# Kernel tuning notes

Hardware: AMD Instinct MI355X
Metric: run time of the kernel (lower is better)

Reference implementation:

```python
"""One inference step of a hybrid diffusion / flow-matching backbone (4 interleaved layers).

Layer i uses token mixer (i mod 4). The mixers are 0 = multi-scale pooling, 1 = grouped-query attention
with QK-norm and 2-D axial rotary positions, 2 = differential attention, and 3 = windowed GQA
(+-128 tokens) with a learned per-head sink logit. Every layer is followed by a gated ConvFFN.
Every sub-layer is pre-RMSNorm plus adaLN modulation (shift, scale, gate) from SiLU(cond). Context
tokens use the learned vector c_ctx as cond, and latent tokens use the per-request c.

Context tokens form an un-noised prefix of the same trunk. They read only context tokens. Latent
tokens attend in one softmax to their latent keys (all of them, or their band) plus all context keys.
Pooling and the FFN convolution treat context and latent as separate sequences.

Inputs:
  x_prompt      (BATCH, SEQ, D_MODEL)          context tokens of group (i)
  x_sample      (DEC_BATCH, DEC_SEQ, D_MODEL)  noisy latent tokens of group (ii), grid width GRID_W
  cache_gqa_k / cache_gqa_v  (DEC_BATCH, N_GQA, PAST_LEN, N_KV, HEAD_DIM)
  cache_diff_k  (DEC_BATCH, N_DIFF, PAST_LEN, DIFF_HEADS, 2, HEAD_DIM)
  cache_diff_v  (DEC_BATCH, N_DIFF, PAST_LEN, DIFF_HEADS, 2*HEAD_DIM)
  cache_win_k / cache_win_v  (DEC_BATCH, N_WIN, PAST_LEN, N_KV, HEAD_DIM)
  c             (DEC_BATCH, D_MODEL)  conditioning of the denoising requests
  c_ctx         (D_MODEL,)            learned conditioning vector of context tokens
  followed by the weights.
Output tuple (y_prompt, y_sample, gqa_k, gqa_v, diff_k, diff_v, win_k, win_v):
  y_prompt (BATCH, SEQ, D_MODEL), y_sample (DEC_BATCH, DEC_SEQ, D_MODEL).
  The remaining six arrays are the context keys/values of group (i), with leading dim BATCH and
  PAST_LEN replaced by SEQ, in the same layouts as the cache_* inputs.
"""
import math
import jax, jax.numpy as jnp
from jax import lax

D_MODEL = 1024
BATCH = 16
SEQ = 256
DEPTH = 4
DEC_BATCH = 2
DEC_SEQ = 1024
PAST_LEN = 256

GRID_W = 64
N_MIXERS = 4
HEAD_DIM = 64
N_HEADS = D_MODEL // HEAD_DIM
N_KV = N_HEADS // 4
GQA_GROUP = N_HEADS // N_KV
DIFF_HEADS = D_MODEL // (2 * HEAD_DIM)
POOL_WINDOWS = (2, 4, 8, 16)
POOL_GROUPS = len(POOL_WINDOWS)
POOL_CH = D_MODEL // POOL_GROUPS
WINDOW = 128
Q_BLOCK = 128
D_FF = ((8 * D_MODEL // 3 + 127) // 128) * 128
CONV_W = 3
ROPE_THETA = 10000.0
EPS = 1e-6
NEG = -1e30
N_POOL = (DEPTH + 3) // 4
N_GQA = (DEPTH + 2) // 4
N_DIFF = (DEPTH + 1) // 4
N_WIN = DEPTH // 4


F32 = jnp.float32


def rmsnorm(x, g):
    xf = x.astype(F32)
    y = xf * lax.rsqrt(jnp.mean(xf * xf, axis=-1, keepdims=True) + EPS)
    return (y * g.astype(F32)).astype(x.dtype)


def modulation(cvec, w_mod, b_mod):
    m = jax.nn.silu(cvec) @ w_mod + b_mod
    return jnp.split(m, 6, axis=-1)


def modulate(h, shift, scale):
    return h * (1 + scale) + shift


def rope_tables(S):
    rows = S // GRID_W
    row = jnp.repeat(jnp.arange(rows), GRID_W).astype(F32)
    col = jnp.tile(jnp.arange(GRID_W), rows).astype(F32)
    half = HEAD_DIM // 2
    inv = ROPE_THETA ** (-jnp.arange(0, half, 2, dtype=F32) / half)
    ang = jnp.stack([row[:, None] * inv, col[:, None] * inv], axis=1)
    return jnp.cos(ang), jnp.sin(ang)


def apply_rope(x, cos, sin):
    shp = x.shape
    xa = x.astype(F32).reshape(shp[:-1] + (2, 2, HEAD_DIM // 4))
    x1, x2 = xa[..., 0, :], xa[..., 1, :]
    bshape = (shp[1],) + (1,) * (x.ndim - 3) + (2, HEAD_DIM // 4)
    cs, sn = cos.reshape(bshape), sin.reshape(bshape)
    out = jnp.stack([x1 * cs - x2 * sn, x2 * cs + x1 * sn], axis=-2)
    return out.reshape(shp).astype(x.dtype)


def pool_mix(h, w_pool, scale):
    B, S, D = h.shape
    hf = h.astype(F32)
    cs = jnp.concatenate([jnp.zeros((B, 1, D), F32), jnp.cumsum(hf, axis=1)], axis=1)
    t = jnp.arange(S)
    outs = []
    for g, w in enumerate(POOL_WINDOWS):
        lo = jnp.clip(t - w // 2, 0, S)
        hi = jnp.clip(t - w // 2 + w, 0, S)
        sl = slice(g * POOL_CH, (g + 1) * POOL_CH)
        csg = cs[:, :, sl]
        cnt = (hi - lo).astype(F32)[None, :, None]
        pooled = (csg[:, hi] - csg[:, lo]) / cnt - hf[:, :, sl]
        outs.append(pooled.astype(h.dtype) @ w_pool[g])
    return jnp.concatenate(outs, axis=-1) * scale


def conv_ffn(h, w_in, conv_w, conv_b, w_out):
    u = h @ w_in
    up = jnp.pad(u, ((0, 0), (1, 1), (0, 0)))
    uc = up[:, :-2] * conv_w[0] + up[:, 1:-1] * conv_w[1] + up[:, 2:] * conv_w[2] + conv_b
    a, b = jnp.split(uc, 2, axis=-1)
    return (jax.nn.silu(a) * b) @ w_out


def gqa_proj(h, w_qkv, qn, kn):
    B, S, _ = h.shape
    qkv = h @ w_qkv
    nq, nk = N_HEADS * HEAD_DIM, N_KV * HEAD_DIM
    q = qkv[..., :nq].reshape(B, S, N_HEADS, HEAD_DIM)
    k = qkv[..., nq:nq + nk].reshape(B, S, N_KV, HEAD_DIM)
    v = qkv[..., nq + nk:].reshape(B, S, N_KV, HEAD_DIM)
    return rmsnorm(q, qn), rmsnorm(k, kn), v


def gqa_attend(q, k, v, sink=None):
    B, S, H, Dh = q.shape
    nb = S // Q_BLOCK
    qb = q.reshape(B, nb, Q_BLOCK, N_KV, GQA_GROUP, Dh).transpose(1, 0, 2, 3, 4, 5)
    scale = Dh ** -0.5

    def one(qblk):
        s = jnp.einsum('bqkgd,blkd->bkgql', qblk, k).astype(F32) * scale
        if sink is not None:
            col = jnp.broadcast_to(sink.astype(F32).reshape(1, N_KV, GQA_GROUP, 1, 1), s.shape[:-1] + (1,))
            p = jax.nn.softmax(jnp.concatenate([s, col], axis=-1), axis=-1)[..., :-1]
        else:
            p = jax.nn.softmax(s, axis=-1)
        return jnp.einsum('bkgql,blkd->bqkgd', p.astype(v.dtype), v)

    o = lax.map(one, qb)
    return o.transpose(1, 0, 2, 3, 4, 5).reshape(B, S, H * Dh)


def window_attend(q, k_lat, v_lat, k_ctx, v_ctx, sink):
    B, S, H, Dh = q.shape
    nb = S // Q_BLOCK
    scale = Dh ** -0.5

    def band(a):
        ap = jnp.pad(a, ((0, 0), (WINDOW, WINDOW), (0, 0), (0, 0)))
        ab = ap.reshape(B, nb + 2, Q_BLOCK, N_KV, Dh)
        return jnp.concatenate([ab[:, :-2], ab[:, 1:-1], ab[:, 2:]], axis=2)

    kw, vw = band(k_lat), band(v_lat)
    qb = q.reshape(B, nb, Q_BLOCK, N_KV, GQA_GROUP, Dh)
    s_loc = jnp.einsum('bnqkgd,bnlkd->bnkgql', qb, kw).astype(F32) * scale
    s_ctx = jnp.einsum('bnqkgd,blkd->bnkgql', qb, k_ctx).astype(F32) * scale
    qi = jnp.arange(Q_BLOCK)[:, None]
    kj = jnp.arange(3 * Q_BLOCK)[None, :]
    kpos = jnp.arange(nb)[:, None, None] * Q_BLOCK - Q_BLOCK + kj
    valid = (jnp.abs(kj - Q_BLOCK - qi) <= WINDOW)[None] & (kpos >= 0) & (kpos < S)
    s_loc = jnp.where(valid[None, :, None, None], s_loc, NEG)
    col = jnp.broadcast_to(sink.astype(F32).reshape(1, 1, N_KV, GQA_GROUP, 1, 1), s_loc.shape[:-1] + (1,))
    p = jax.nn.softmax(jnp.concatenate([s_loc, s_ctx, col], axis=-1), axis=-1)
    nl = 3 * Q_BLOCK
    p_loc = p[..., :nl].astype(v_lat.dtype)
    p_ctx = p[..., nl:-1].astype(v_lat.dtype)
    o = jnp.einsum('bnkgql,bnlkd->bnqkgd', p_loc, vw) + jnp.einsum('bnkgql,blkd->bnqkgd', p_ctx, v_ctx)
    return o.reshape(B, S, H * Dh)


def diff_proj(h, w_qkv, qn, kn):
    B, S, _ = h.shape
    qkv = h @ w_qkv
    q = qkv[..., :D_MODEL].reshape(B, S, DIFF_HEADS, 2, HEAD_DIM)
    k = qkv[..., D_MODEL:2 * D_MODEL].reshape(B, S, DIFF_HEADS, 2, HEAD_DIM)
    v = qkv[..., 2 * D_MODEL:].reshape(B, S, DIFF_HEADS, 2 * HEAD_DIM)
    return rmsnorm(q, qn), rmsnorm(k, kn), v


def diff_attend(q, k, v, lam):
    B, S, H, _, Dh = q.shape
    nb = S // Q_BLOCK
    qb = q.reshape(B, nb, Q_BLOCK, H, 2, Dh).transpose(1, 0, 2, 3, 4, 5)
    scale = Dh ** -0.5

    def one(qblk):
        s = jnp.einsum('bqhcd,blhcd->bhcql', qblk, k).astype(F32) * scale
        p = jax.nn.softmax(s, axis=-1)
        pd = p[:, :, 0] - lam * p[:, :, 1]
        return jnp.einsum('bhql,blhe->bqhe', pd.astype(v.dtype), v)

    o = lax.map(one, qb)
    return o.transpose(1, 0, 2, 3, 4).reshape(B, S, H, 2 * Dh)


def diff_lambda(lq1, lk1, lq2, lk2, lambda_init):
    return (jnp.exp(jnp.sum(lq1.astype(F32) * lk1.astype(F32)))
            - jnp.exp(jnp.sum(lq2.astype(F32) * lk2.astype(F32))) + lambda_init)


def diff_out(o, sub_g, lambda_init, w_o):
    B, S = o.shape[:2]
    o = rmsnorm(o, sub_g) * (1.0 - lambda_init)
    return o.reshape(B, S, D_MODEL) @ w_o


def setup_inputs(seed: int = 0) -> dict:
    key = jax.random.key(seed)
    ks = iter(jax.random.split(key, 64))
    nrm = lambda shape, s=1.0: jax.random.normal(next(ks), shape, F32) * s
    D, F = D_MODEL, D_FF
    return {
        "x_prompt": nrm((BATCH, SEQ, D)),
        "x_sample": nrm((DEC_BATCH, DEC_SEQ, D)),
        "cache_gqa_k": nrm((DEC_BATCH, N_GQA, PAST_LEN, N_KV, HEAD_DIM)),
        "cache_gqa_v": nrm((DEC_BATCH, N_GQA, PAST_LEN, N_KV, HEAD_DIM)),
        "cache_diff_k": nrm((DEC_BATCH, N_DIFF, PAST_LEN, DIFF_HEADS, 2, HEAD_DIM)),
        "cache_diff_v": nrm((DEC_BATCH, N_DIFF, PAST_LEN, DIFF_HEADS, 2 * HEAD_DIM)),
        "cache_win_k": nrm((DEC_BATCH, N_WIN, PAST_LEN, N_KV, HEAD_DIM)),
        "cache_win_v": nrm((DEC_BATCH, N_WIN, PAST_LEN, N_KV, HEAD_DIM)),
        "c": nrm((DEC_BATCH, D)),
        "c_ctx": nrm((D,)),
        "norm1_g": 1.0 + nrm((DEPTH, D), 0.05),
        "norm2_g": 1.0 + nrm((DEPTH, D), 0.05),
        "w_mod": nrm((DEPTH, D, 6 * D), 0.5 * D ** -0.5),
        "b_mod": nrm((DEPTH, 6 * D), 0.02),
        "ffn_w_in": nrm((DEPTH, D, 2 * F), D ** -0.5),
        "ffn_conv_w": nrm((DEPTH, CONV_W, 2 * F), CONV_W ** -0.5),
        "ffn_conv_b": nrm((DEPTH, 2 * F), 0.02),
        "ffn_w_out": nrm((DEPTH, F, D), F ** -0.5),
        "pool_w": nrm((N_POOL, POOL_GROUPS, POOL_CH, POOL_CH), POOL_CH ** -0.5),
        "pool_scale": 1.0 + nrm((N_POOL, D), 0.1),
        "gqa_w_qkv": nrm((N_GQA, D, (N_HEADS + 2 * N_KV) * HEAD_DIM), D ** -0.5),
        "gqa_q_norm": 1.0 + nrm((N_GQA, HEAD_DIM), 0.05),
        "gqa_k_norm": 1.0 + nrm((N_GQA, HEAD_DIM), 0.05),
        "gqa_w_o": nrm((N_GQA, N_HEADS * HEAD_DIM, D), (N_HEADS * HEAD_DIM) ** -0.5),
        "diff_w_qkv": nrm((N_DIFF, D, 3 * D), D ** -0.5),
        "diff_q_norm": 1.0 + nrm((N_DIFF, HEAD_DIM), 0.05),
        "diff_k_norm": 1.0 + nrm((N_DIFF, HEAD_DIM), 0.05),
        "diff_lambda_q1": nrm((N_DIFF, HEAD_DIM), 0.1),
        "diff_lambda_k1": nrm((N_DIFF, HEAD_DIM), 0.1),
        "diff_lambda_q2": nrm((N_DIFF, HEAD_DIM), 0.1),
        "diff_lambda_k2": nrm((N_DIFF, HEAD_DIM), 0.1),
        "diff_sub_norm": 1.0 + nrm((N_DIFF, 2 * HEAD_DIM), 0.05),
        "diff_w_o": nrm((N_DIFF, D, D), D ** -0.5),
        "win_w_qkv": nrm((N_WIN, D, (N_HEADS + 2 * N_KV) * HEAD_DIM), D ** -0.5),
        "win_q_norm": 1.0 + nrm((N_WIN, HEAD_DIM), 0.05),
        "win_k_norm": 1.0 + nrm((N_WIN, HEAD_DIM), 0.05),
        "win_sink": nrm((N_WIN, N_HEADS), 0.5),
        "win_w_o": nrm((N_WIN, N_HEADS * HEAD_DIM, D), (N_HEADS * HEAD_DIM) ** -0.5),
    }


def reference(x_prompt, x_sample, cache_gqa_k, cache_gqa_v, cache_diff_k, cache_diff_v,
              cache_win_k, cache_win_v, c, c_ctx, norm1_g, norm2_g, w_mod, b_mod,
              ffn_w_in, ffn_conv_w, ffn_conv_b, ffn_w_out, pool_w, pool_scale,
              gqa_w_qkv, gqa_q_norm, gqa_k_norm, gqa_w_o,
              diff_w_qkv, diff_q_norm, diff_k_norm, diff_lambda_q1, diff_lambda_k1,
              diff_lambda_q2, diff_lambda_k2, diff_sub_norm, diff_w_o,
              win_w_qkv, win_q_norm, win_k_norm, win_sink, win_w_o):
    xp, xs = x_prompt, x_sample
    cos, sin = rope_tables(xs.shape[1])
    gk, gv, dk, dv, wk, wv = [], [], [], [], [], []
    for i in range(DEPTH):
        m, j = i % N_MIXERS, i // N_MIXERS
        p_sh1, p_sc1, p_g1, p_sh2, p_sc2, p_g2 = modulation(c_ctx, w_mod[i], b_mod[i])
        s_sh1, s_sc1, s_g1, s_sh2, s_sc2, s_g2 = [t[:, None, :] for t in modulation(c, w_mod[i], b_mod[i])]
        hp = modulate(rmsnorm(xp, norm1_g[i]), p_sh1, p_sc1)
        hs = modulate(rmsnorm(xs, norm1_g[i]), s_sh1, s_sc1)
        if m == 0:
            op = pool_mix(hp, pool_w[j], pool_scale[j])
            os_ = pool_mix(hs, pool_w[j], pool_scale[j])
        elif m == 1:
            q, k, v = gqa_proj(hp, gqa_w_qkv[j], gqa_q_norm[j], gqa_k_norm[j])
            gk.append(k); gv.append(v)
            op = gqa_attend(q, k, v) @ gqa_w_o[j]
            q, k, v = gqa_proj(hs, gqa_w_qkv[j], gqa_q_norm[j], gqa_k_norm[j])
            q, k = apply_rope(q, cos, sin), apply_rope(k, cos, sin)
            k_all = jnp.concatenate([cache_gqa_k[:, j], k], axis=1)
            v_all = jnp.concatenate([cache_gqa_v[:, j], v], axis=1)
            os_ = gqa_attend(q, k_all, v_all) @ gqa_w_o[j]
        elif m == 2:
            lam_init = 0.8 - 0.6 * math.exp(-0.3 * i)
            lam = diff_lambda(diff_lambda_q1[j], diff_lambda_k1[j], diff_lambda_q2[j], diff_lambda_k2[j], lam_init)
            q, k, v = diff_proj(hp, diff_w_qkv[j], diff_q_norm[j], diff_k_norm[j])
            dk.append(k); dv.append(v)
            op = diff_out(diff_attend(q, k, v, lam), diff_sub_norm[j], lam_init, diff_w_o[j])
            q, k, v = diff_proj(hs, diff_w_qkv[j], diff_q_norm[j], diff_k_norm[j])
            q, k = apply_rope(q, cos, sin), apply_rope(k, cos, sin)
            k_all = jnp.concatenate([cache_diff_k[:, j], k], axis=1)
            v_all = jnp.concatenate([cache_diff_v[:, j], v], axis=1)
            os_ = diff_out(diff_attend(q, k_all, v_all, lam), diff_sub_norm[j], lam_init, diff_w_o[j])
        else:
            q, k, v = gqa_proj(hp, win_w_qkv[j], win_q_norm[j], win_k_norm[j])
            wk.append(k); wv.append(v)
            op = gqa_attend(q, k, v, win_sink[j]) @ win_w_o[j]
            q, k, v = gqa_proj(hs, win_w_qkv[j], win_q_norm[j], win_k_norm[j])
            q, k = apply_rope(q, cos, sin), apply_rope(k, cos, sin)
            os_ = window_attend(q, k, v, cache_win_k[:, j], cache_win_v[:, j], win_sink[j]) @ win_w_o[j]
        xp = xp + p_g1 * op
        xs = xs + s_g1 * os_
        hp = modulate(rmsnorm(xp, norm2_g[i]), p_sh2, p_sc2)
        hs = modulate(rmsnorm(xs, norm2_g[i]), s_sh2, s_sc2)
        xp = xp + p_g2 * conv_ffn(hp, ffn_w_in[i], ffn_conv_w[i], ffn_conv_b[i], ffn_w_out[i])
        xs = xs + s_g2 * conv_ffn(hs, ffn_w_in[i], ffn_conv_w[i], ffn_conv_b[i], ffn_w_out[i])
    new_gqa_k = jnp.stack(gk, axis=1)
    new_gqa_v = jnp.stack(gv, axis=1)
    new_diff_k = jnp.stack(dk, axis=1)
    new_diff_v = jnp.stack(dv, axis=1)
    new_win_k = jnp.stack(wk, axis=1)
    new_win_v = jnp.stack(wv, axis=1)
    return (xp, xs, new_gqa_k, new_gqa_v, new_diff_k, new_diff_v, new_win_k, new_win_v)
```

## Files before the change

### kernel.hip

```cpp
#ifndef HOST_EMU
#include <hip/hip_runtime.h>
#include <hip/hip_cooperative_groups.h>
#include <cstdio>
#include <cstdint>
#include <cmath>
namespace cg = cooperative_groups;
#endif

#ifndef CFG_BATCH
#define CFG_BATCH 16
#endif
#ifndef FUSE_CONV
#define FUSE_CONV 1
#endif
#ifndef CFG_DFF
#define CFG_DFF 2816
#endif

namespace cfg {
constexpr int D = 1024, BATCH = CFG_BATCH, SEQ = 256, DEC_BATCH = 2, DEC_SEQ = 1024, PAST = 256;
constexpr int TCTX = BATCH * SEQ, TLAT = DEC_BATCH * DEC_SEQ, T = TCTX + TLAT;
constexpr int DFF = CFG_DFF, DFF2 = 2 * DFF;
constexpr int NCOND = 3, MODW = 6 * D;
constexpr float EPS = 1e-6f;
}
using namespace cfg;

typedef unsigned short bf16_t;
#ifdef HOST_EMU
static inline float bf2f(bf16_t v) { unsigned u = (unsigned)v << 16; float f; memcpy(&f, &u, 4); return f; }
static inline bf16_t f2bf(float f) { unsigned u; memcpy(&u, &f, 4); return (bf16_t)((u + 0x7fffu + ((u >> 16) & 1u)) >> 16); }
#else
__device__ __forceinline__ float bf2f(bf16_t v) { return __uint_as_float((unsigned)v << 16); }
__device__ __forceinline__ bf16_t f2bf(float f) { unsigned u = __float_as_uint(f); return (bf16_t)((u + 0x7fffu + ((u >> 16) & 1u)) >> 16); }
#endif

__device__ __forceinline__ int tok_cond(int t) { return t < TCTX ? 0 : 1 + (t - TCTX) / DEC_SEQ; }
__device__ __forceinline__ void tok_seq(int t, int& s0, int& L) {
  if (t < TCTX) { s0 = (t / SEQ) * SEQ; L = SEQ; } else { s0 = TCTX + ((t - TCTX) / DEC_SEQ) * DEC_SEQ; L = DEC_SEQ; }
}
__device__ __forceinline__ float silu_f(float x) { return x / (1.0f + expf(-x)); }

#ifdef HOST_EMU
static inline long opaque_tid() { return (long)blockIdx.x * blockDim.x + threadIdx.x; }
#else
__device__ __forceinline__ long opaque_tid() { int t = (int)(blockIdx.x * blockDim.x + threadIdx.x); asm volatile("" : "+v"(t)); return (long)t; }
#endif
#define GRID_STRIDE(idx, total) \
  for (long idx = opaque_tid(), _gs = (long)gridDim.x * blockDim.x; idx < (long)(total); idx += _gs)

__device__ void nk_copy_x(const float* xp, const float* xs, float* X) {
  GRID_STRIDE(i, (long)T * D) X[i] = i < (long)TCTX * D ? xp[i] : xs[i - (long)TCTX * D];
}

__device__ void nk_mod(const float* c, const float* c_ctx, const float* w_mod, const float* b_mod, float* MOD, int nlayer) {
  GRID_STRIDE(i, (long)nlayer * NCOND * MODW) {
    const int n = (int)(i % MODW), cd = (int)((i / MODW) % NCOND), l = (int)(i / ((long)MODW * NCOND));
    const float* cv = cd == 0 ? c_ctx : c + (cd - 1) * D;
    const float* w = w_mod + (long)l * D * MODW + n;
    float acc = 0.f;
    for (int k = 0; k < D; ++k) acc += silu_f(cv[k]) * w[(long)k * MODW];
    MOD[i] = acc + b_mod[(long)l * MODW + n];
  }
}

__device__ void nk_rope_table(float* ROPE) {
  GRID_STRIDE(i, (long)DEC_SEQ * 32) {
    const int pos = (int)(i / 32), a = (int)((i / 16) % 2), f = (int)(i % 16);
    const float inv = powf(10000.0f, -(float)(2 * f) / 32.0f), ang = (a == 0 ? (float)(pos / 64) : (float)(pos % 64)) * inv;
    ROPE[2 * i] = cosf(ang); ROPE[2 * i + 1] = sinf(ang);
  }
}

__device__ void nk_wt(const float* W, int K, int N, bf16_t* WT) {
  GRID_STRIDE(i, (long)K * N) { const int n = (int)(i / K), k = (int)(i % K); WT[i] = f2bf(W[(long)k * N + n]); }
}

__device__ void nk_rstd(const float* X, float* RSTD) {
  GRID_STRIDE(t, T) {
    const float* x = X + t * D; float ss = 0.f;
    for (int d = 0; d < D; ++d) ss += x[d] * x[d];
    RSTD[t] = 1.0f / sqrtf(ss / (float)D + EPS);
  }
}

__device__ void nk_normmod(const float* X, const float* RSTD, const float* g, const float* MODl, int sh_chunk, int sc_chunk, bf16_t* Hb) {
  GRID_STRIDE(i, (long)T * D) {
    const int t = (int)(i / D), d = (int)(i % D); const float* m = MODl + (long)tok_cond(t) * MODW;
    Hb[i] = f2bf(X[i] * RSTD[t] * g[d] * (1.0f + m[sc_chunk * D + d]) + m[sh_chunk * D + d]);
  }
}

__device__ void nk_gemm_bf(const bf16_t* A, int lda, const bf16_t* Bt, int ldb, bf16_t* C, int ldc, int M, int N, int K) {
  GRID_STRIDE(i, (long)M * N) {
    const int t = (int)(i / N), n = (int)(i % N); const bf16_t* a = A + (long)t * lda; const bf16_t* b = Bt + (long)n * ldb;
    float acc = 0.f;
    for (int k = 0; k < K; ++k) acc += bf2f(a[k]) * bf2f(b[k]);
    C[(long)t * ldc + n] = f2bf(acc);
  }
}

__device__ void nk_gemm_res(const bf16_t* A, int lda, int a_pn_step, const bf16_t* Bt, int ldb, float* X, int M, int N, int K,
                            const float* MODl, int gate_chunk, const float* colscale) {
  GRID_STRIDE(i, (long)M * N) {
    const int t = (int)(i / N), n = (int)(i % N); const bf16_t* a = A + (long)t * lda + (n / 256) * a_pn_step; const bf16_t* b = Bt + (long)n * ldb;
    float acc = 0.f;
    for (int k = 0; k < K; ++k) acc += bf2f(a[k]) * bf2f(b[k]);
    if (colscale) acc *= colscale[n];
    X[(long)t * D + n] += MODl[(long)tok_cond(t) * MODW + gate_chunk * D + n] * acc;
  }
}

__device__ void nk_pool(const bf16_t* Hb, bf16_t* PDb) {
  GRID_STRIDE(i, (long)T * D) {
    const int t = (int)(i / D), d = (int)(i % D), g = d / 256, w = 2 << g; int s0, L; tok_seq(t, s0, L);
    const int pos = t - s0; int lo = pos - w / 2, hi = pos - w / 2 + w; lo = lo < 0 ? 0 : lo; hi = hi > L ? L : hi;
    float s = 0.f;
    for (int j = lo; j < hi; ++j) s += bf2f(Hb[(long)(s0 + j) * D + d]);
    PDb[i] = f2bf(s / (float)(hi - lo) - bf2f(Hb[i]));
  }
}

__device__ void nk_qknorm_rope(bf16_t* QKV, int ld, int nq, int nk, int kcol0, const float* qn, const float* kn, float* kout) {
  GRID_STRIDE(i, (long)T * (nq + nk)) {
    const int t = (int)(i / (nq + nk)), s = (int)(i % (nq + nk));
    bf16_t* v = QKV + (long)t * ld + (s < nq ? s * 64 : kcol0 + (s - nq) * 64); const float* w = s < nq ? qn : kn;
    float ss = 0.f;
    for (int d = 0; d < 64; ++d) ss += bf2f(v[d]) * bf2f(v[d]);
    const float r = 1.0f / sqrtf(ss / 64.0f + EPS);
    if (t < TCTX) {
      for (int d = 0; d < 64; ++d) { const float y = bf2f(v[d]) * r * w[d]; v[d] = f2bf(y); if (s >= nq) kout[(long)t * (nk * 64) + (s - nq) * 64 + d] = y; }
    } else {
      const int pos = (t - TCTX) % DEC_SEQ; const float prow = (float)(pos / 64), pcol = (float)(pos % 64);
      for (int a = 0; a < 2; ++a)
        for (int f = 0; f < 16; ++f) {
          const float inv = powf(10000.0f, -(float)(2 * f) / 32.0f), ang = (a == 0 ? prow : pcol) * inv, cs = cosf(ang), sn = sinf(ang);
          const int i1 = a * 32 + f, i2 = a * 32 + 16 + f; const float x1 = bf2f(v[i1]) * r * w[i1], x2 = bf2f(v[i2]) * r * w[i2];
          v[i1] = f2bf(x1 * cs - x2 * sn); v[i2] = f2bf(x2 * cs + x1 * sn);
        }
    }
  }
}

__device__ void nk_copy_cols_f(const bf16_t* S, int ld, int col0, int width, int rows, float* out) {
  GRID_STRIDE(i, (long)rows * width) { const int t = (int)(i / width), j = (int)(i % width); out[i] = bf2f(S[(long)t * ld + col0 + j]); }
}

__device__ __forceinline__ float dot64_bb(const bf16_t* a, const bf16_t* b) {
  float s = 0.f;
  for (int d = 0; d < 64; ++d) s += bf2f(a[d]) * bf2f(b[d]);
  return s;
}
__device__ __forceinline__ float dot64_bf(const bf16_t* a, const float* b) {
  float s = 0.f;
  for (int d = 0; d < 64; ++d) s += bf2f(a[d]) * bf2f(f2bf(b[d]));
  return s;
}

template <int MODE>
__device__ void nk_attn(const bf16_t* QKV, int ld, int kcol0, int vcol0, const float* ck, const float* cv, int cld,
                        const float* sink, const float* lq1, const float* lk1, const float* lq2, const float* lk2, float lam_init, bf16_t* O) {
  GRID_STRIDE(i, (long)T * 64) {
    const int t = (int)(i / 64), r = (int)(i % 64); const bool lat = t >= TCTX; int s0, L; tok_seq(t, s0, L);
    const int b = lat ? (t - TCTX) / DEC_SEQ : 0, ncache = lat ? PAST : 0;
    int jlo = 0, jhi = L - 1;
    if (MODE == 1 && lat) { const int pos = t - s0; jlo = pos - 128 < 0 ? 0 : pos - 128; jhi = pos + 128 > L - 1 ? L - 1 : pos + 128; }
    if (MODE != 2) {
      const int h = r / 4, ch = r % 4, koff = (h / 4) * 64, voff = (h / 4) * 64 + ch * 16; const bf16_t* q = QKV + (long)t * ld + h * 64;
      float m = -3.0e38f;
      for (int p = 0; p < ncache; ++p) m = fmaxf(m, dot64_bf(q, ck + (long)(b * PAST + p) * cld + koff) * 0.125f);
      for (int j = jlo; j <= jhi; ++j) m = fmaxf(m, dot64_bb(q, QKV + (long)(s0 + j) * ld + kcol0 + koff) * 0.125f);
      if (MODE == 1) m = fmaxf(m, sink[h]);
      float sum = 0.f, o[16];
#pragma unroll
      for (int e = 0; e < 16; ++e) o[e] = 0.f;
      for (int p = 0; p < ncache; ++p) {
        const float pr = expf(dot64_bf(q, ck + (long)(b * PAST + p) * cld + koff) * 0.125f - m); sum += pr; const float* v = cv + (long)(b * PAST + p) * cld + voff;
#pragma unroll
        for (int e = 0; e < 16; ++e) o[e] += pr * v[e];
      }
      for (int j = jlo; j <= jhi; ++j) {
        const float pr = expf(dot64_bb(q, QKV + (long)(s0 + j) * ld + kcol0 + koff) * 0.125f - m); sum += pr; const bf16_t* v = QKV + (long)(s0 + j) * ld + vcol0 + voff;
#pragma unroll
        for (int e = 0; e < 16; ++e) o[e] += pr * bf2f(v[e]);
      }
      if (MODE == 1) sum += expf(sink[h] - m);
#pragma unroll
      for (int e = 0; e < 16; ++e) O[(long)t * D + h * 64 + ch * 16 + e] = f2bf(o[e] / sum);
    } else {
      float d1 = 0.f, d2 = 0.f;
      for (int d = 0; d < 64; ++d) { d1 += lq1[d] * lk1[d]; d2 += lq2[d] * lk2[d]; }
      const float lam = expf(d1) - expf(d2) + lam_init;
      const int hd = r / 8, ch = r % 8, voff = hd * 128 + ch * 16; float res[16];
#pragma unroll
      for (int e = 0; e < 16; ++e) res[e] = 0.f;
      for (int c = 0; c < 2; ++c) {
        const int koff = hd * 128 + c * 64; const bf16_t* q = QKV + (long)t * ld + koff;
        float m = -3.0e38f;
        for (int p = 0; p < ncache; ++p) m = fmaxf(m, dot64_bf(q, ck + (long)(b * PAST + p) * cld + koff) * 0.125f);
        for (int j = jlo; j <= jhi; ++j) m = fmaxf(m, dot64_bb(q, QKV + (long)(s0 + j) * ld + kcol0 + koff) * 0.125f);
        float sum = 0.f, o[16];
#pragma unroll
        for (int e = 0; e < 16; ++e) o[e] = 0.f;
        for (int p = 0; p < ncache; ++p) {
          const float pr = expf(dot64_bf(q, ck + (long)(b * PAST + p) * cld + koff) * 0.125f - m); sum += pr; const float* v = cv + (long)(b * PAST + p) * cld + voff;
#pragma unroll
          for (int e = 0; e < 16; ++e) o[e] += pr * v[e];
        }
        for (int j = jlo; j <= jhi; ++j) {
          const float pr = expf(dot64_bb(q, QKV + (long)(s0 + j) * ld + kcol0 + koff) * 0.125f - m); sum += pr; const bf16_t* v = QKV + (long)(s0 + j) * ld + vcol0 + voff;
#pragma unroll
          for (int e = 0; e < 16; ++e) o[e] += pr * bf2f(v[e]);
        }
        const float f = (c == 0 ? 1.0f : -lam) / sum;
#pragma unroll
        for (int e = 0; e < 16; ++e) res[e] += f * o[e];
      }
#pragma unroll
      for (int e = 0; e < 16; ++e) O[(long)t * D + voff + e] = f2bf(res[e]);
    }
  }
}

__device__ void nk_subnorm(bf16_t* O, const float* sub_g, float factor) {
  GRID_STRIDE(i, (long)T * 8) {
    bf16_t* o = O + i * 128; float ss = 0.f;
    for (int e = 0; e < 128; ++e) ss += bf2f(o[e]) * bf2f(o[e]);
    const float r = factor / sqrtf(ss / 128.0f + EPS);
    for (int e = 0; e < 128; ++e) o[e] = f2bf(bf2f(o[e]) * r * sub_g[e]);
  }
}

__device__ void nk_convgate(const bf16_t* U, const float* cw, const float* cb, bf16_t* G) {
  GRID_STRIDE(i, (long)T * DFF) {
    const int t = (int)(i / DFF), f = (int)(i % DFF); int s0, L; tok_seq(t, s0, L); const int pos = t - s0; float uc[2];
#pragma unroll
    for (int hf = 0; hf < 2; ++hf) {
      const int col = hf * DFF + f; const bf16_t* u = U + (long)t * DFF2 + col;
      float a = bf2f(u[0]) * cw[DFF2 + col] + cb[col];
      if (pos > 0) a += bf2f(u[-DFF2]) * cw[col];
      if (pos < L - 1) a += bf2f(u[DFF2]) * cw[2 * DFF2 + col];
      uc[hf] = a;
    }
    G[i] = f2bf(silu_f(uc[0]) * uc[1]);
  }
}

#ifndef HOST_EMU
#ifndef USE_ENGINE
#define USE_ENGINE 1
#endif
namespace pg8 {
#define PG8_LAS __attribute__((address_space(3)))
typedef unsigned short bf16_t;
typedef short bf16x8 __attribute__((ext_vector_type(8)));
typedef float f32x4 __attribute__((ext_vector_type(4)));
typedef unsigned u32x4 __attribute__((ext_vector_type(4)));
typedef unsigned u32x2v __attribute__((ext_vector_type(2)));
constexpr int BM = 256, BK = 64, HALF = 128, HTB = HALF * BK * 2  , STAGE_BYTES = 8 * HTB, NXCD = 8, WGM = 8;

__host__ __device__ __forceinline__ int lds_byte(int r, int c) { const int st = (r >> 4) * 2 + (c >> 5), rr = r & 15, cc = c & 31, ob = rr * 64 + cc * 2; return st * 1024 + (ob ^ (((ob >> 9) & 1) << 5)); }
__host__ __device__ __forceinline__ void stage_rc(int b, int& R, int& C) { const int st = b / 1024, sb = b % 1024, swz = sb ^ (((sb >> 9) & 1) << 5); R = (st >> 1) * 16 + swz / 64; C = (st & 1) * 32 + (swz % 64) / 2; }
__host__ __device__ __forceinline__ int perm32(int rho) { const int n = rho >> 4, i = rho & 15; return 8 * (i >> 2) + 4 * n + (i & 3); }

struct Unit { int pm, pn, kh; };
struct Gemm { const bf16_t* A; const bf16_t* Bt; int M, N, K, lda, ldb, a_pn_step, ksplit; };

struct StaticOrder {
    int nM, nN, nwg, G, c, ks;
    __host__ __device__ void init(int M, int N, int G_, int c_, int ks_ = 1) { nM = M / BM; nN = (N / BM) * ks_; nwg = nM * nN; G = G_; c = c_; ks = ks_; }
    __host__ __device__ bool next(int i, Unit& u) const {
        const long L = (long)i * G + c; if (L >= nwg) return false;
        int wgid = (int)L; { const int q = nwg / NXCD, r = nwg % NXCD, xcd = wgid % NXCD, off = wgid / NXCD; wgid = (xcd < r ? xcd * (q + 1) : r * (q + 1) + (xcd - r) * q) + off; }
        const int nig = WGM * nN, gid = wgid / nig, fm = gid * WGM, gsz = (nM - fm) < WGM ? (nM - fm) : WGM;
        u.pm = fm + ((wgid % nig) % gsz); const int pv = (wgid % nig) / gsz; u.kh = pv % ks; u.pn = pv / ks; return true;
    }
    __device__ __forceinline__ void a_ready(const Unit&) const {}
    __device__ __forceinline__ void done(const Unit&) const {}
};

__device__ __forceinline__ unsigned cvt_pk_bf16(float lo, float hi) { unsigned r; asm volatile("v_cvt_pk_bf16_f32 %0, %1, %2" : "=v"(r) : "v"(lo), "v"(hi)); return r; }
typedef float f32x2 __attribute__((ext_vector_type(2)));
__device__ __forceinline__ f32x2 gelu_pk(f32x2 v) {
    const f32x2 av = __builtin_elementwise_abs(v), d = av * 0.2316418882f + 1.0f;
    f32x2 t; t.x = __builtin_amdgcn_rcpf(d.x); t.y = __builtin_amdgcn_rcpf(d.y);
    f32x2 q = t * 0.5307027145f + (-0.7265760135f); q = q * t + 0.7107068705f; q = q * t + (-0.142248368f); q = q * t + 0.127414796f; q = q * t;
    const f32x2 s = (v * v) * (-0.72134752044f);
    f32x2 e; e.x = __builtin_amdgcn_exp2f(s.x); e.y = __builtin_amdgcn_exp2f(s.y);
    const f32x2 m = v * (q * e), r = v - m;
    f32x2 o; o.x = v.x < 0.f ? m.x : r.x; o.y = v.y < 0.f ? m.y : r.y; return o;
}

template <int ACT  > struct EpiBf16 {
    static constexpr bool PERM = true, AFTER_DRAIN = false; static_assert(ACT == 0 || ACT == 1, "EpiBf16: ACT is 0 (none) or 1 (gelu_pk)");
    bf16_t* O; int ldc; const float* bias; int split_cols; size_t split_stride; float scale0;
    __device__ __forceinline__ void operator()(const f32x4 (&acc)[2][2][4][2], const Unit& u, int wr, int wc, int fr, int fq) const {
        const int row0 = u.pm * BM + wr * 64 + fr; int colt = u.pn * BM; bf16_t* base = O;
        float sc = 1.f; if (split_cols) { const int t = colt / split_cols; base += (size_t)t * split_stride; colt -= t * split_cols; if (t == 0) sc = scale0; }
        const int col0 = colt + wc * 32 + 8 * fq, bcol0 = u.pn * BM + wc * 32 + 8 * fq;
        f32x4 bv[2][2];
#pragma unroll
        for (int bj = 0; bj < 2; ++bj)
#pragma unroll
            for (int n = 0; n < 2; ++n) bv[bj][n] = bias ? *(const f32x4*)(bias + bcol0 + bj * HALF + 4 * n) : (f32x4){0.f, 0.f, 0.f, 0.f};
#pragma unroll
        for (int ai = 0; ai < 2; ++ai)
#pragma unroll
            for (int m = 0; m < 4; ++m) { bf16_t* rowp = base + (size_t)(row0 + ai * HALF + m * 16) * ldc + col0;
#pragma unroll
                for (int bj = 0; bj < 2; ++bj) { f32x4 v0 = acc[ai][bj][m][0] + bv[bj][0], v1 = acc[ai][bj][m][1] + bv[bj][1];
                    if (ACT == 1) { f32x2 a = gelu_pk((f32x2){v0[0], v0[1]}), b = gelu_pk((f32x2){v0[2], v0[3]}), c = gelu_pk((f32x2){v1[0], v1[1]}), d = gelu_pk((f32x2){v1[2], v1[3]});
                        v0 = (f32x4){a.x, a.y, b.x, b.y}; v1 = (f32x4){c.x, c.y, d.x, d.y}; }
                    v0 = v0 * sc; v1 = v1 * sc; u32x4 w; w.x = cvt_pk_bf16(v0[0], v0[1]); w.y = cvt_pk_bf16(v0[2], v0[3]); w.z = cvt_pk_bf16(v1[0], v1[1]); w.w = cvt_pk_bf16(v1[2], v1[3]);
                    *(u32x4*)(rowp + bj * HALF) = w; } }
    }
};

struct EpiRes {
    static constexpr bool PERM = false, AFTER_DRAIN = false;
    float* X; const float* Xin_c; const float* Xin_l; const float* MODl; int gate_chunk; const float* colscale; const float* pend; float* slab;
    __device__ __forceinline__ void operator()(const f32x4 (&acc)[2][2][4][2], const Unit& u, int wr, int wc, int fr, int fq) const {
        const int row0 = u.pm * BM + wr * 64 + fr, col0 = u.pn * BM + wc * 32 + 4 * fq;
        const int trow = u.pm * BM; const int cond = trow < TCTX ? 0 : 1 + (trow - TCTX) / DEC_SEQ;
        const float* gate = MODl + (size_t)cond * MODW + gate_chunk * D;
        f32x4 gv[2][2];
#pragma unroll
        for (int bj = 0; bj < 2; ++bj)
#pragma unroll
            for (int n = 0; n < 2; ++n) { gv[bj][n] = *(const f32x4*)(gate + col0 + bj * HALF + n * 16); if (colscale) gv[bj][n] = gv[bj][n] * *(const f32x4*)(colscale + col0 + bj * HALF + n * 16); }
        if (u.kh == 0) {
#pragma unroll
          for (int ai = 0; ai < 2; ++ai)
#pragma unroll
            for (int m = 0; m < 4; ++m) { const size_t off = (size_t)(row0 + ai * HALF + m * 16) * D + col0;
#pragma unroll
                for (int bj = 0; bj < 2; ++bj)
#pragma unroll
                    for (int n = 0; n < 2; ++n) { f32x4* p = (f32x4*)(X + off + bj * HALF + n * 16); f32x4 v = *(const f32x4*)((trow < TCTX ? Xin_c : Xin_l) + off + bj * HALF + n * 16) + gv[bj][n] * acc[ai][bj][m][n];
                        if (pend) v = v + *(const f32x4*)(pend + off + bj * HALF + n * 16);
                        *p = v; }
                asm volatile("" ::: "memory"); }
        } else {
#pragma unroll
          for (int ai = 0; ai < 2; ++ai)
#pragma unroll
            for (int m = 0; m < 4; ++m) { const size_t off = (size_t)(row0 + ai * HALF + m * 16) * D + col0;
#pragma unroll
                for (int bj = 0; bj < 2; ++bj)
#pragma unroll
                    for (int n = 0; n < 2; ++n) *(f32x4*)(slab + off + bj * HALF + n * 16) = gv[bj][n] * acc[ai][bj][m][n]; }
        }
    }
};

struct EpiConv {
    static constexpr bool PERM = true, AFTER_DRAIN = false;
    bf16_t* G; const float* cw; const float* cb; float* edgebuf; PG8_LAS unsigned* E;
    __device__ __forceinline__ static unsigned perm(unsigned v, int src4) { return (unsigned)__builtin_amdgcn_ds_bpermute(src4, (int)v); }
    __device__ __forceinline__ static float lo(unsigned u) { return __uint_as_float(u << 16); }
    __device__ __forceinline__ static float hi(unsigned u) { return __uint_as_float(u & 0xffff0000u); }
    __device__ __forceinline__ void operator()(const f32x4 (&acc)[2][2][4][2], const Unit& u, int wr, int wc, int fr_in, int fq_in) const {
        int fr = fr_in, fq = fq_in; asm volatile("" : "+v"(fr), "+v"(fq));
        const int lane = fq * 16 + fr, srcP4 = ((lane & 48) | ((fr + 15) & 15)) << 2, srcN4 = ((lane & 48) | ((fr + 1) & 15)) << 2;
        const int lc = wc * 32 + 8 * fq;
        unsigned pk[2][2][4][4];
#pragma unroll
        for (int ai = 0; ai < 2; ++ai)
#pragma unroll
          for (int bj = 0; bj < 2; ++bj)
#pragma unroll
            for (int m = 0; m < 4; ++m)
#pragma unroll
              for (int n = 0; n < 2; ++n) { const f32x4 v = acc[ai][bj][m][n]; pk[ai][bj][m][2 * n] = cvt_pk_bf16(v[0], v[1]); pk[ai][bj][m][2 * n + 1] = cvt_pk_bf16(v[2], v[3]); }
        if (fr == 0 || fr == 15) { const int which = fr == 0 ? 0 : 1;
#pragma unroll
          for (int ai = 0; ai < 2; ++ai)
#pragma unroll
            for (int bj = 0; bj < 2; ++bj) { u32x4 w;
              if (fr == 0) { w.x = pk[ai][bj][0][0]; w.y = pk[ai][bj][0][1]; w.z = pk[ai][bj][0][2]; w.w = pk[ai][bj][0][3]; } else { w.x = pk[ai][bj][3][0]; w.y = pk[ai][bj][3][1]; w.z = pk[ai][bj][3][2]; w.w = pk[ai][bj][3][3]; }
              *(PG8_LAS u32x4*)(E + (((ai * 2 + wr) * 2 + which) * 2 + bj) * 64 + (lc >> 1)) = w; } }
        if (u.pm * BM >= TCTX) { const bool top = (wr == 0 && fr < 2), bot = (wr == 1 && fr >= 14);
          if (top || bot) { const int r4 = top ? fr : fr - 12; float* eb = edgebuf + ((size_t)((u.pm - TCTX / BM) * (DFF / 128) + u.pn) * 4 + r4) * 256 + lc;
#pragma unroll
            for (int bj = 0; bj < 2; ++bj) { unsigned q0, q1, q2, q3;
              if (top) { q0 = pk[0][bj][0][0]; q1 = pk[0][bj][0][1]; q2 = pk[0][bj][0][2]; q3 = pk[0][bj][0][3]; } else { q0 = pk[1][bj][3][0]; q1 = pk[1][bj][3][1]; q2 = pk[1][bj][3][2]; q3 = pk[1][bj][3][3]; }
              *(f32x4*)(eb + bj * 128) = (f32x4){lo(q0), hi(q0), lo(q1), hi(q1)}; *(f32x4*)(eb + bj * 128 + 4) = (f32x4){lo(q2), hi(q2), lo(q3), hi(q3)}; } } }
        asm volatile("s_waitcnt lgkmcnt(0)" ::: "memory"); __builtin_amdgcn_s_barrier(); asm volatile("" ::: "memory");
        const int gcol = u.pn * 128 + lc;
#pragma unroll
        for (int ai = 0; ai < 2; ++ai) {
          float ca[4][8];
#pragma unroll
          for (int bj = 0; bj < 2; ++bj) {
            const int col = bj * DFF + gcol;
            float w0[8], w1[8], w2[8], bb[8];
#pragma unroll
            for (int e = 0; e < 8; e += 4) { const f32x4 a0 = *(const f32x4*)(cw + col + e), a1 = *(const f32x4*)(cw + DFF2 + col + e), a2 = *(const f32x4*)(cw + 2 * DFF2 + col + e), a3 = *(const f32x4*)(cb + col + e);
#pragma unroll
              for (int q = 0; q < 4; ++q) { w0[e + q] = a0[q]; w1[e + q] = a1[q]; w2[e + q] = a2[q]; bb[e + q] = a3[q]; } }
            u32x4 eP = (u32x4){0u, 0u, 0u, 0u}, eN = (u32x4){0u, 0u, 0u, 0u};
            if (wr == 1) eP = *(const PG8_LAS u32x4*)(E + (((ai * 2 + 0) * 2 + 1) * 2 + bj) * 64 + (lc >> 1));
            else if (ai == 1) eP = *(const PG8_LAS u32x4*)(E + (((0 * 2 + 1) * 2 + 1) * 2 + bj) * 64 + (lc >> 1));
            if (wr == 0) eN = *(const PG8_LAS u32x4*)(E + (((ai * 2 + 1) * 2 + 0) * 2 + bj) * 64 + (lc >> 1));
            else if (ai == 0) eN = *(const PG8_LAS u32x4*)(E + (((1 * 2 + 0) * 2 + 0) * 2 + bj) * 64 + (lc >> 1));
            unsigned spm1[4] = {eP.x, eP.y, eP.z, eP.w}, sn0[4];
#pragma unroll
            for (int h = 0; h < 4; ++h) sn0[h] = perm(pk[ai][bj][0][h], srcN4);
#pragma unroll
            for (int m = 0; m < 4; ++m) {
              unsigned sp[4], sn1[4] = {eN.x, eN.y, eN.z, eN.w};
#pragma unroll
              for (int h = 0; h < 4; ++h) { sp[h] = perm(pk[ai][bj][m][h], srcP4); if (m < 3) sn1[h] = perm(pk[ai][bj][m < 3 ? m + 1 : 3][h], srcN4); }
#pragma unroll
              for (int h = 0; h < 4; ++h) {
                const unsigned pv = fr == 0 ? spm1[h] : sp[h], nx = fr == 15 ? sn1[h] : sn0[h], cu = pk[ai][bj][m][h];
                const float c0 = lo(cu) * w1[2 * h] + bb[2 * h] + lo(pv) * w0[2 * h] + lo(nx) * w2[2 * h];
                const float c1 = hi(cu) * w1[2 * h + 1] + bb[2 * h + 1] + hi(pv) * w0[2 * h + 1] + hi(nx) * w2[2 * h + 1];
                if (bj == 0) { ca[m][2 * h] = c0; ca[m][2 * h + 1] = c1; }
                else { ca[m][2 * h] = ca[m][2 * h] / (1.0f + __expf(-ca[m][2 * h])) * c0; ca[m][2 * h + 1] = ca[m][2 * h + 1] / (1.0f + __expf(-ca[m][2 * h + 1])) * c1; }
                spm1[h] = sp[h]; sn0[h] = sn1[h];
              }
              if (bj == 1) { u32x4 w; w.x = cvt_pk_bf16(ca[m][0], ca[m][1]); w.y = cvt_pk_bf16(ca[m][2], ca[m][3]); w.z = cvt_pk_bf16(ca[m][4], ca[m][5]); w.w = cvt_pk_bf16(ca[m][6], ca[m][7]);
                *(u32x4*)(G + (size_t)(u.pm * BM + ai * HALF + wr * 64 + m * 16 + fr) * DFF + gcol) = w; }
            }
            asm volatile("" ::: "memory");
          }
        }
    }
};

template <class Epi, class Sched, bool ALIGN_EPI = false, bool SP2 = false>
__device__ __forceinline__ void gemm_phase(PG8_LAS unsigned char* lds, const Gemm g, const Sched& S, const Epi& E) {
    int tid_ = threadIdx.x; asm volatile("" : "+v"(tid_));
    const int tid = tid_, wid = __builtin_amdgcn_readfirstlane(tid >> 6), lane = tid & 63, wr = wid >> 2, wc = wid & 3, fr = lane & 15, fq = lane >> 4;
    const int K = g.K / g.ksplit, nt = K / BK;
    unsigned voffA[2], voffB[2];
#pragma unroll
    for (int i = 0; i < 2; ++i) { int R, C; stage_rc(tid * 16 + i * 8192, R, C); const int Rb = Epi::PERM ? ((R & ~31) + perm32(R & 31)) : R;
        voffA[i] = (unsigned)(R * g.lda + C) * 2u; voffB[i] = (unsigned)(Rb * g.ldb + C) * 2u; }
    const size_t kstep = (size_t)(BK * 2);
    const size_t hstepA = (size_t)HALF * g.lda * 2, hstepB = (size_t)HALF * g.ldb * 2;
    const size_t tstepA = 2 * hstepA, tstepB = 2 * hstepB, pnstepA = (size_t)g.a_pn_step * 2, khstep = (size_t)K * 2;
    const unsigned ldsw = (unsigned)wid * 1024u;
    const int aoff = lds_byte(wr * 64 + fr, fq * 8), boff = lds_byte(wc * 32 + fr, fq * 8);
#define PG8_SA(b, h) (((b) * 2 + (h)) * HTB)
#define PG8_SB(b, h) ((4 + (b) * 2 + (h)) * HTB)
#define PG8_STAGE(bufoff, gbase, voff) do { _Pragma("unroll") for (int _i = 0; _i < 2; ++_i) \
        __builtin_amdgcn_global_load_lds((const unsigned*)((const char*)(gbase) + (voff)[_i]), (PG8_LAS unsigned*)(lds + (bufoff) + ldsw + _i * 8192), 16, 0, 0); } while (0)
#define PG8_LDA(dst, b, h) do { _Pragma("unroll") for (int m = 0; m < 4; ++m) _Pragma("unroll") for (int k = 0; k < 2; ++k) dst[m][k] = *(const PG8_LAS bf16x8*)(lds + PG8_SA(b, h) + aoff + m * 2048 + k * 1024); } while (0)
#define PG8_LDB(dst, b, h) do { _Pragma("unroll") for (int n = 0; n < 2; ++n) _Pragma("unroll") for (int k = 0; k < 2; ++k) dst[n][k] = *(const PG8_LAS bf16x8*)(lds + PG8_SB(b, h) + boff + n * 2048 + k * 1024); } while (0)
#define PG8_MMA(ai, bj, At, Bt) do { __builtin_amdgcn_s_setprio(1); _Pragma("unroll") for (int m = 0; m < 4; ++m) _Pragma("unroll") for (int n = 0; n < 2; ++n) _Pragma("unroll") for (int k = 0; k < 2; ++k) \
        acc[ai][bj][m][n] = __builtin_amdgcn_mfma_f32_16x16x32_bf16(Bt[n][k], At[m][k], acc[ai][bj][m][n], 0, 0, 0); __builtin_amdgcn_s_setprio(0); } while (0)
#define PG8_WAIT_V(n) asm volatile("s_waitcnt vmcnt(" #n ")" ::: "memory")
#define PG8_WAIT_L(n) asm volatile("s_waitcnt lgkmcnt(" #n ")" ::: "memory")
#define PG8_BAR __builtin_amdgcn_s_barrier()
#define PG8_SCHED __builtin_amdgcn_sched_barrier(0)
    Unit cur, nxt; int ui = 0;
    if (!S.next(0, cur)) return;
    f32x4 acc[2][2][4][2];
#pragma unroll
    for (int a = 0; a < 2; ++a)
#pragma unroll
        for (int b = 0; b < 2; ++b)
#pragma unroll
            for (int m = 0; m < 4; ++m)
#pragma unroll
                for (int n = 0; n < 2; ++n) acc[a][b][m][n] = (f32x4){0.f, 0.f, 0.f, 0.f};
    bf16x8 At[4][2], B0[2][2], B1[2][2];
    const char* cA = (const char*)g.A + (size_t)cur.pm * tstepA + (size_t)cur.pn * pnstepA + (size_t)cur.kh * khstep; const char* cB = (const char*)g.Bt + (size_t)cur.pn * tstepB + (size_t)cur.kh * khstep;
    S.a_ready(cur);
    if constexpr (SP2) {
        PG8_STAGE(PG8_SB(0, 0), cB, voffB); PG8_STAGE(PG8_SB(0, 1), cB + hstepB, voffB); PG8_STAGE(PG8_SA(0, 0), cA, voffA); PG8_STAGE(PG8_SA(0, 1), cA + hstepA, voffA);
        if (wr == 1) PG8_BAR;
        PG8_WAIT_V(2); PG8_BAR;
        PG8_STAGE(PG8_SB(1, 0), cB + kstep, voffB); PG8_STAGE(PG8_SA(1, 0), cA + kstep, voffA); PG8_STAGE(PG8_SB(1, 1), cB + hstepB + kstep, voffB);
        PG8_WAIT_V(6); PG8_BAR;
    } else {
        PG8_STAGE(PG8_SB(0, 0), cB, voffB); PG8_STAGE(PG8_SA(0, 0), cA, voffA); PG8_STAGE(PG8_SB(0, 1), cB + hstepB, voffB); PG8_STAGE(PG8_SA(0, 1), cA + hstepA, voffA);
        if (wr == 1) PG8_BAR;
        PG8_WAIT_V(4); PG8_BAR;
        PG8_STAGE(PG8_SB(1, 0), cB + kstep, voffB); PG8_STAGE(PG8_SA(1, 0), cA + kstep, voffA); PG8_STAGE(PG8_SB(1, 1), cB + hstepB + kstep, voffB);
        PG8_WAIT_V(6); PG8_BAR;
    }
    for (;;) {
        const bool has_next = S.next(ui + 1, nxt);
        const char* nA = has_next ? (const char*)g.A + (size_t)nxt.pm * tstepA + (size_t)nxt.pn * pnstepA + (size_t)nxt.kh * khstep : cA; const char* nB = has_next ? (const char*)g.Bt + (size_t)nxt.pn * tstepB + (size_t)nxt.kh * khstep : cB;
        for (int t = 0; t < nt; t += 2) {
            const bool last = (t == nt - 2);
            const char* a1 = cA + (size_t)(t + 1) * kstep;
            const char* a2 = last ? nA : cA + (size_t)(t + 2) * kstep; const char* b2 = last ? nB : cB + (size_t)(t + 2) * kstep;
            const char* a3 = a2 + kstep; const char* b3 = b2 + kstep;
            if (last && has_next) S.a_ready(nxt);
            if constexpr (SP2) {
            PG8_LDB(B0, 0, 0); PG8_LDB(B1, 0, 1); PG8_SCHED; PG8_LDA(At, 0, 0); PG8_STAGE(PG8_SA(1, 1), a1 + hstepA, voffA);
            PG8_WAIT_V(8); PG8_WAIT_L(0); PG8_BAR; PG8_MMA(0, 0, At, B0); PG8_MMA(0, 1, At, B1); PG8_BAR; PG8_SCHED;
            PG8_LDA(At, 0, 1); PG8_STAGE(PG8_SB(0, 0), b2, voffB); PG8_STAGE(PG8_SB(0, 1), b2 + hstepB, voffB); PG8_STAGE(PG8_SA(0, 0), a2, voffA);
            PG8_WAIT_V(8); PG8_WAIT_L(0); PG8_BAR; PG8_MMA(1, 0, At, B0); PG8_MMA(1, 1, At, B1); PG8_BAR; PG8_SCHED;
            PG8_LDB(B0, 1, 0); PG8_LDB(B1, 1, 1); PG8_SCHED; PG8_LDA(At, 1, 0); PG8_STAGE(PG8_SA(0, 1), a2 + hstepA, voffA);
            PG8_WAIT_V(8); PG8_WAIT_L(0); PG8_BAR; PG8_MMA(0, 0, At, B0); PG8_MMA(0, 1, At, B1); PG8_BAR; PG8_SCHED;
            PG8_LDA(At, 1, 1); PG8_STAGE(PG8_SB(1, 0), b3, voffB); PG8_STAGE(PG8_SB(1, 1), b3 + hstepB, voffB); PG8_STAGE(PG8_SA(1, 0), a3, voffA);
            PG8_WAIT_V(8); PG8_WAIT_L(0); PG8_BAR; PG8_MMA(1, 0, At, B0); PG8_MMA(1, 1, At, B1); PG8_BAR; PG8_SCHED;
            } else {
            PG8_LDB(B0, 0, 0); PG8_SCHED; PG8_LDA(At, 0, 0); PG8_STAGE(PG8_SA(1, 1), a1 + hstepA, voffA);
            PG8_WAIT_L(8); PG8_BAR; PG8_WAIT_L(0); PG8_MMA(0, 0, At, B0); PG8_BAR; PG8_SCHED;
            PG8_LDB(B1, 0, 1); PG8_STAGE(PG8_SB(0, 0), b2, voffB);
            PG8_BAR; PG8_WAIT_L(0); PG8_MMA(0, 1, At, B1); PG8_BAR;
            PG8_LDA(At, 0, 1); PG8_STAGE(PG8_SA(0, 0), a2, voffA);
            PG8_BAR; PG8_WAIT_L(0); PG8_MMA(1, 0, At, B0); PG8_BAR; PG8_SCHED;
            PG8_STAGE(PG8_SB(0, 1), b2 + hstepB, voffB);
            PG8_WAIT_V(6); PG8_BAR; PG8_MMA(1, 1, At, B1); PG8_BAR;
            PG8_LDB(B0, 1, 0); PG8_SCHED; PG8_LDA(At, 1, 0); PG8_STAGE(PG8_SA(0, 1), a2 + hstepA, voffA);
            PG8_WAIT_L(8); PG8_BAR; PG8_WAIT_L(0); PG8_MMA(0, 0, At, B0); PG8_BAR; PG8_SCHED;
            PG8_LDB(B1, 1, 1); PG8_STAGE(PG8_SB(1, 0), b3, voffB);
            PG8_BAR; PG8_WAIT_L(0); PG8_MMA(0, 1, At, B1); PG8_BAR;
            PG8_LDA(At, 1, 1); PG8_STAGE(PG8_SA(1, 0), a3, voffA);
            PG8_BAR; PG8_WAIT_L(0); PG8_MMA(1, 0, At, B0); PG8_BAR; PG8_SCHED;
            PG8_STAGE(PG8_SB(1, 1), b3 + hstepB, voffB);
            PG8_WAIT_V(6); PG8_BAR; PG8_MMA(1, 1, At, B1); PG8_BAR;
            }
        }
        if constexpr (ALIGN_EPI) { if (wr == 0) PG8_BAR; }
        if constexpr (!Epi::AFTER_DRAIN) { E(acc, cur, wr, wc, fr, fq); S.done(cur); }
        if (!has_next) break;
#pragma unroll
        for (int a = 0; a < 2; ++a)
#pragma unroll
            for (int b = 0; b < 2; ++b)
#pragma unroll
                for (int m = 0; m < 4; ++m)
#pragma unroll
                    for (int n = 0; n < 2; ++n) acc[a][b][m][n] = (f32x4){0.f, 0.f, 0.f, 0.f};
        cur = nxt; cA = nA; cB = nB; ++ui;
        if constexpr (ALIGN_EPI) { if (wr == 1) PG8_BAR; }
    }
    PG8_WAIT_V(0);
    if constexpr (!ALIGN_EPI) { if (wr == 0) PG8_BAR; }
    PG8_BAR;
    if constexpr (Epi::AFTER_DRAIN) { E.fused(acc, cur, wr, wc, fr, fq, lds, wid, lane); S.done(cur); }
#undef PG8_SA
#undef PG8_SB
#undef PG8_STAGE
#undef PG8_LDA
#undef PG8_LDB
#undef PG8_MMA
#undef PG8_WAIT_V
#undef PG8_WAIT_L
#undef PG8_BAR
#undef PG8_SCHED
}
}
#endif

enum { I_XP, I_XS, I_CGK, I_CGV, I_CDK, I_CDV, I_CWK, I_CWV, I_C, I_CCTX, I_N1G, I_N2G, I_WMOD, I_BMOD, I_FWIN, I_FCW, I_FCB, I_FWOUT,
       I_POOLW, I_POOLS, I_GQKV, I_GQN, I_GKN, I_GWO, I_DQKV, I_DQN, I_DKN, I_DLQ1, I_DLK1, I_DLQ2, I_DLK2, I_DSUB, I_DWO,
       I_WQKV, I_WQN, I_WKN, I_WSINK, I_WWO, N_IN };
struct Params { const float* in[N_IN]; float* out; unsigned char* ws; };
#ifdef HOST_EMU
static inline const float* pin(const Params& P, int i) { return P.in[i]; }
#else
__device__ __forceinline__ const float* pin(const Params& P, int i) { asm volatile("" : "+s"(i)); return P.in[i]; }
#endif

constexpr size_t MiB = (size_t)1 << 20;
constexpr size_t WS_CTL = 1 * MiB + 576 * 1024, CTL_ZERO_BYTES = 16384;
constexpr size_t WS_EDGE = 1 * MiB + 640 * 1024;
constexpr size_t WS_MOD = 0, WS_RSTD = 1 * MiB, WS_ROPE = 1 * MiB + 256 * 1024;
constexpr size_t WS_WIN = 3 * MiB;
constexpr size_t WS_WOUT = WS_WIN + (size_t)4 * DFF2 * D * 2;
constexpr size_t WS_GQKV = WS_WOUT + (size_t)4 * D * DFF * 2;
constexpr size_t WS_GWO = WS_GQKV + (size_t)1536 * D * 2, WS_DQKV = WS_GWO + (size_t)D * D * 2, WS_DWO = WS_DQKV + (size_t)3072 * D * 2;
constexpr size_t WS_WQKV = WS_DWO + (size_t)D * D * 2, WS_WWO = WS_WQKV + (size_t)1536 * D * 2, WS_POOL = WS_WWO + (size_t)D * D * 2;
constexpr size_t WS_HB = WS_POOL + (size_t)1024 * 256 * 2;
constexpr size_t WS_UB = WS_HB + (size_t)T * D * 2;
constexpr size_t WS_QKV = WS_UB, WS_OB = WS_QKV + (size_t)T * 3072 * 2, WS_PD = WS_QKV;
constexpr size_t UB_BYTES = ((size_t)T * DFF2 * 2 > (size_t)T * 4096 * 2) ? (size_t)T * DFF2 * 2 : (size_t)T * 4096 * 2;
constexpr size_t WS_GB = WS_UB + UB_BYTES;
constexpr size_t WS_SA = WS_GB + (size_t)T * DFF * 2, WS_SB = WS_SA + (size_t)T * D * 4;
constexpr size_t WS_END = WS_SB + (size_t)T * D * 4;
static_assert(WS_END <= 256 * MiB, "d_ws map");

constexpr int STEPS_PER_LAYER = 13, N_PRE = 3, N_STEPS = N_PRE + 4 * STEPS_PER_LAYER;

struct Ctx {
  float* out_; unsigned char* ws_;
#ifdef HOST_EMU
  float* out_p() const { return out_; } unsigned char* ws_p() const { return ws_; }
#else
  __device__ __forceinline__ float* out_p() const { float* p = out_; asm volatile("" : "+s"(p)); return p; }
  __device__ __forceinline__ unsigned char* ws_p() const { unsigned char* p = ws_; asm volatile("" : "+s"(p)); return p; }
#endif
  __device__ __forceinline__ float* X() const { return out_p(); }
  __device__ __forceinline__ float* o_gk() const { return out_p() + (size_t)T * D; }
  __device__ __forceinline__ float* o_gv() const { return o_gk() + (size_t)TCTX * 256; }
  __device__ __forceinline__ float* o_dk() const { return o_gv() + (size_t)TCTX * 256; }
  __device__ __forceinline__ float* o_dv() const { return o_dk() + (size_t)TCTX * 1024; }
  __device__ __forceinline__ float* o_wk() const { return o_dv() + (size_t)TCTX * 1024; }
  __device__ __forceinline__ float* o_wv() const { return o_wk() + (size_t)TCTX * 256; }
  __device__ __forceinline__ float* MOD() const { return (float*)(ws_p() + WS_MOD); }
  __device__ __forceinline__ float* RSTD() const { return (float*)(ws_p() + WS_RSTD); }
  __device__ __forceinline__ float* ROPE() const { return (float*)(ws_p() + WS_ROPE); }
  __device__ __forceinline__ bf16_t* bf(size_t off) const { return (bf16_t*)(ws_p() + off); }
  __device__ __forceinline__ bf16_t* WinT() const { return bf(WS_WIN); }
  __device__ __forceinline__ bf16_t* WoutT() const { return bf(WS_WOUT); }
  __device__ __forceinline__ bf16_t* GqkvT() const { return bf(WS_GQKV); }
  __device__ __forceinline__ bf16_t* GwoT() const { return bf(WS_GWO); }
  __device__ __forceinline__ bf16_t* DqkvT() const { return bf(WS_DQKV); }
  __device__ __forceinline__ bf16_t* DwoT() const { return bf(WS_DWO); }
  __device__ __forceinline__ bf16_t* WqkvT() const { return bf(WS_WQKV); }
  __device__ __forceinline__ bf16_t* WwoT() const { return bf(WS_WWO); }
  __device__ __forceinline__ bf16_t* PoolT() const { return bf(WS_POOL); }
  __device__ __forceinline__ bf16_t* Hb() const { return bf(WS_HB); }
  __device__ __forceinline__ bf16_t* Ub() const { return bf(WS_UB); }
  __device__ __forceinline__ bf16_t* QKVb() const { return bf(WS_QKV); }
  __device__ __forceinline__ bf16_t* Ob() const { return bf(WS_OB); }
  __device__ __forceinline__ bf16_t* PDb() const { return bf(WS_PD); }
  __device__ __forceinline__ bf16_t* Gb() const { return bf(WS_GB); }
};
__device__ __forceinline__ Ctx make_ctx(const Params& P) { Ctx c; c.out_ = P.out; c.ws_ = P.ws; return c; }

#ifndef KSPLIT
#define KSPLIT 2
#endif
struct GemmDesc { const bf16_t* A; int lda, a_pn_step; const bf16_t* Bt; int ldb, N, K; bool res; bf16_t* C; int ldc; int gate_chunk; const float* colscale; int ksplit; };
__device__ __forceinline__ bool gemm_desc(int step, const Params& P, const Ctx& c, GemmDesc& g) {
  if (step < N_PRE) return false;
  const int l = (step - N_PRE) / STEPS_PER_LAYER, s = (step - N_PRE) % STEPS_PER_LAYER;
  g.a_pn_step = 0; g.colscale = nullptr; g.C = nullptr; g.ldc = 0; g.gate_chunk = 0; g.res = false; g.ksplit = 1;
  if (s == 2 && l != 0) { const int N = (l == 2) ? 3072 : 1536; g.A = c.Hb(); g.lda = D; g.Bt = c.bf(l == 1 ? WS_GQKV : (l == 2 ? WS_DQKV : WS_WQKV)); g.ldb = D; g.N = N; g.K = D; g.C = c.QKVb(); g.ldc = N; return true; }
  if (s == 7) {
    g.res = true; g.gate_chunk = 2;
    if (l == 0) { g.A = c.PDb(); g.lda = D; g.a_pn_step = 256; g.Bt = c.PoolT(); g.ldb = 256; g.N = D; g.K = 256; g.colscale = pin(P, I_POOLS); }
    else { g.A = c.Ob(); g.lda = D; g.Bt = c.bf(l == 1 ? WS_GWO : (l == 2 ? WS_DWO : WS_WWO)); g.ldb = D; g.N = D; g.K = D; g.ksplit = KSPLIT; }
    return true;
  }
  if (s == 10) { g.A = c.Hb(); g.lda = D; g.Bt = c.WinT() + (size_t)l * DFF2 * D; g.ldb = D; g.N = DFF2; g.K = D; g.C = c.Ub(); g.ldc = DFF2; return true; }
  if (s == 12) { g.res = true; g.gate_chunk = 5; g.A = c.Gb(); g.lda = DFF; g.Bt = c.WoutT() + (size_t)l * D * DFF; g.ldb = DFF; g.N = D; g.K = DFF; g.ksplit = (DFF % 256 == 0) ? KSPLIT : 1; return true; }
  return false;
}

__device__ __forceinline__ void naive_step(int step, const Params& P, const Ctx& c) {
#define IN(i) (pin(P, (i)))
  if (step == 0) { nk_copy_x(IN(I_XP), IN(I_XS), c.X()); return; }
  if (step == 1) { nk_mod(IN(I_C), IN(I_CCTX), IN(I_WMOD), IN(I_BMOD), c.MOD(), 4); nk_rope_table(c.ROPE()); return; }
  if (step == 2) {
    for (int l = 0; l < 4; ++l) { nk_wt(IN(I_FWIN) + (size_t)l * D * DFF2, D, DFF2, c.WinT() + (size_t)l * DFF2 * D); nk_wt(IN(I_FWOUT) + (size_t)l * DFF * D, DFF, D, c.WoutT() + (size_t)l * D * DFF); }
    nk_wt(IN(I_GQKV), D, 1536, c.GqkvT()); nk_wt(IN(I_GWO), D, D, c.GwoT()); nk_wt(IN(I_DQKV), D, 3072, c.DqkvT()); nk_wt(IN(I_DWO), D, D, c.DwoT());
    nk_wt(IN(I_WQKV), D, 1536, c.WqkvT()); nk_wt(IN(I_WWO), D, D, c.WwoT());
    for (int g = 0; g < 4; ++g) nk_wt(IN(I_POOLW) + g * 256 * 256, 256, 256, c.PoolT() + g * 256 * 256);
    return;
  }
  const int l = (step - N_PRE) / STEPS_PER_LAYER, s = (step - N_PRE) % STEPS_PER_LAYER;
  const float* MODl = c.MOD() + (long)l * NCOND * MODW;
  const bool gq = (l == 1 || l == 3);
  const float* qn = IN(l == 1 ? I_GQN : I_WQN); const float* kn = IN(l == 1 ? I_GKN : I_WKN);
  const float* ck = IN(l == 1 ? I_CGK : I_CWK); const float* cv = IN(l == 1 ? I_CGV : I_CWV);
  const float lam_init = 0.8f - 0.6f * expf(-0.3f * (float)l);
  GemmDesc g;
  if (gemm_desc(step, P, c, g)) {
    if (g.res) nk_gemm_res(g.A, g.lda, g.a_pn_step, g.Bt, g.ldb, c.X(), T, g.N, g.K, MODl, g.gate_chunk, g.colscale);
    else nk_gemm_bf(g.A, g.lda, g.Bt, g.ldb, g.C, g.ldc, T, g.N, g.K);
    return;
  }
  switch (s) {
    case 0: nk_rstd(c.X(), c.RSTD()); break;
    case 1: nk_normmod(c.X(), c.RSTD(), IN(I_N1G) + l * D, MODl, 0, 1, c.Hb()); break;
    case 2: if (l == 0) nk_pool(c.Hb(), c.PDb()); break;
    case 3:
      if (l == 0) break;
      if (gq) { nk_qknorm_rope(c.QKVb(), 1536, 16, 4, 1024, qn, kn, l == 1 ? c.o_gk() : c.o_wk()); nk_copy_cols_f(c.QKVb(), 1536, 1280, 256, TCTX, l == 1 ? c.o_gv() : c.o_wv()); }
      else { nk_qknorm_rope(c.QKVb(), 3072, 16, 16, 1024, IN(I_DQN), IN(I_DKN), c.o_dk()); nk_copy_cols_f(c.QKVb(), 3072, 2048, 1024, TCTX, c.o_dv()); }
      break;
    case 5:
      if (l == 0) break;
      if (l == 1) nk_attn<0>(c.QKVb(), 1536, 1024, 1280, ck, cv, 256, nullptr, nullptr, nullptr, nullptr, nullptr, 0.f, c.Ob());
      else if (l == 3) nk_attn<1>(c.QKVb(), 1536, 1024, 1280, ck, cv, 256, IN(I_WSINK), nullptr, nullptr, nullptr, nullptr, 0.f, c.Ob());
      else nk_attn<2>(c.QKVb(), 3072, 1024, 2048, IN(I_CDK), IN(I_CDV), 1024, nullptr, IN(I_DLQ1), IN(I_DLK1), IN(I_DLQ2), IN(I_DLK2), lam_init, c.Ob());
      break;
    case 6: if (l == 2) nk_subnorm(c.Ob(), IN(I_DSUB), 1.0f - lam_init); break;
    case 8: nk_rstd(c.X(), c.RSTD()); break;
    case 9: nk_normmod(c.X(), c.RSTD(), IN(I_N2G) + l * D, MODl, 3, 4, c.Hb()); break;
    case 11: nk_convgate(c.Ub(), IN(I_FCW) + (long)l * 3 * DFF2, IN(I_FCB) + (long)l * DFF2, c.Gb()); break;
    default: break;
  }
#undef IN
}
__device__ __forceinline__ bool step_is_noop(int step) {
  if (step < N_PRE) return false;
  const int l = (step - N_PRE) / STEPS_PER_LAYER, s = (step - N_PRE) % STEPS_PER_LAYER;
  if (s == 4) return true;
  if (l == 0 && (s == 3 || s == 5)) return true;
  if (l != 2 && s == 6) return true;
  return false;
}


#ifndef HOST_EMU
#define LAS __attribute__((address_space(3)))
typedef float f32x4 __attribute__((ext_vector_type(4)));
typedef float f32x2 __attribute__((ext_vector_type(2)));
typedef unsigned u32x4 __attribute__((ext_vector_type(4)));
typedef unsigned u32x2 __attribute__((ext_vector_type(2)));
typedef __bf16 bf16x2_t __attribute__((ext_vector_type(2)));
__device__ __forceinline__ unsigned pk_bf16(float lo, float hi) { f32x2 v = {lo, hi}; bf16x2_t b = __builtin_convertvector(v, bf16x2_t); return __builtin_bit_cast(unsigned, b); }
__device__ __forceinline__ float bf_lo(unsigned u) { return __uint_as_float(u << 16); }
__device__ __forceinline__ float bf_hi(unsigned u) { return __uint_as_float(u & 0xffff0000u); }
__device__ __forceinline__ int opaque_i(int v) { asm volatile("" : "+v"(v)); return v; }
__device__ __forceinline__ int opaque_block() { int b = (int)blockIdx.x; asm volatile("" : "+s"(b)); return b; }
__device__ __forceinline__ float shx(float v, int mask, int lane) { return __int_as_float(__builtin_amdgcn_ds_bpermute((lane ^ mask) << 2, __float_as_int(v))); }
__device__ __forceinline__ float wave_sum(float v, int lane) {
#pragma unroll
  for (int o = 1; o < 64; o <<= 1) v += shx(v, o, lane);
  return v;
}
struct WaveId { int lane, wave, gw, ngw; };
__device__ __forceinline__ WaveId wave_id() { WaveId w; const int tid = opaque_i((int)threadIdx.x); w.lane = tid & 63; w.wave = __builtin_amdgcn_readfirstlane(tid >> 6); w.gw = opaque_block() * 8 + w.wave; w.ngw = (int)gridDim.x * 8; return w; }

__device__ __forceinline__ void ph_norm(const float* Xc, const float* Xl, const float* pend, const float* g, const float* MODl, int sh_chunk, int sc_chunk, bf16_t* Hb) {
  const WaveId w = wave_id();
  for (int t = w.gw; t < T; t += w.ngw) {
    const f32x4* xr = (const f32x4*)((t < TCTX ? Xc : Xl) + (size_t)t * D) + w.lane;
    f32x4 v[4]; float ss = 0.f;
#pragma unroll
    for (int j = 0; j < 4; ++j) { v[j] = xr[64 * j]; if (pend) v[j] = v[j] + ((const f32x4*)(pend + (size_t)t * D) + w.lane)[64 * j]; ss += (v[j].x * v[j].x + v[j].y * v[j].y) + (v[j].z * v[j].z + v[j].w * v[j].w); }
    const float rstd = 1.0f / sqrtf(wave_sum(ss, w.lane) / (float)D + EPS);
    const float* m = MODl + (size_t)tok_cond(t) * MODW;
    u32x2* o = (u32x2*)(Hb + (size_t)t * D) + w.lane;
#pragma unroll
    for (int j = 0; j < 4; ++j) {
      const int col = 4 * w.lane + 256 * j;
      const f32x4 gg = *(const f32x4*)(g + col), sc = *(const f32x4*)(m + sc_chunk * D + col), sh = *(const f32x4*)(m + sh_chunk * D + col);
      const f32x4 y = v[j] * rstd * gg * (1.0f + sc) + sh;
      u32x2 pk; pk.x = pk_bf16(y.x, y.y); pk.y = pk_bf16(y.z, y.w); o[64 * j] = pk;
    }
  }
}

__device__ __forceinline__ void unpack8(const u32x4 r, float (&x)[8]) { x[0] = bf_lo(r.x); x[1] = bf_hi(r.x); x[2] = bf_lo(r.y); x[3] = bf_hi(r.y); x[4] = bf_lo(r.z); x[5] = bf_hi(r.z); x[6] = bf_lo(r.w); x[7] = bf_hi(r.w); }
__device__ __forceinline__ u32x4 pack8(const float (&y)[8]) { u32x4 r; r.x = pk_bf16(y[0], y[1]); r.y = pk_bf16(y[2], y[3]); r.z = pk_bf16(y[4], y[5]); r.w = pk_bf16(y[6], y[7]); return r; }

__device__ __forceinline__ void ph_pool(const bf16_t* Hb, bf16_t* PDb) {
  const int tid0 = (opaque_block() * 512 + opaque_i((int)threadIdx.x)), nth = (int)(gridDim.x * blockDim.x);
  for (int i = tid0; i < T * 128; i += nth) {
    const int t = i >> 7, c8 = i & 127, g = c8 >> 5, wdw = 2 << g; int s0, L; tok_seq(t, s0, L);
    const int pos = t - s0; int lo = pos - wdw / 2, hi = pos - wdw / 2 + wdw; lo = lo < 0 ? 0 : lo; hi = hi > L ? L : hi;
    float acc[8], x[8];
#pragma unroll
    for (int e = 0; e < 8; ++e) acc[e] = 0.f;
    for (int j = lo; j < hi; ++j) { unpack8(*(const u32x4*)(Hb + (size_t)(s0 + j) * D + 8 * c8), x);
#pragma unroll
      for (int e = 0; e < 8; ++e) acc[e] += x[e]; }
    unpack8(*(const u32x4*)(Hb + (size_t)t * D + 8 * c8), x);
    const float cnt = (float)(hi - lo); float y[8];
#pragma unroll
    for (int e = 0; e < 8; ++e) y[e] = acc[e] / cnt - x[e];
    *(u32x4*)(PDb + (size_t)t * D + 8 * c8) = pack8(y);
  }
}

__device__ __forceinline__ void ph_qkpost(bf16_t* QKV, int ld, int nq, int nk, int nv, int kcol0, int vcol0, const float* qn, const float* kn, const float* rope, float* kout, float* vout) {
  const WaveId w = wave_id(); const int NG = (nq + nk + nv) >> 3, sl = w.lane >> 3, j = w.lane & 7;
  for (int it = w.gw; it < T * NG; it += w.ngw) {
    const int t = it / NG, sg = it - t * NG, slot = sg * 8 + sl; const bool lat = t >= TCTX;
    const int kind = slot < nq ? 0 : (slot < nq + nk ? 1 : 2);
    const int col = kind == 0 ? slot * 64 : (kind == 1 ? kcol0 + (slot - nq) * 64 : vcol0 + (slot - nq - nk) * 64);
    bf16_t* p = QKV + (size_t)t * ld + col + 8 * j;
    float x[8], y[8]; unpack8(*(const u32x4*)p, x);
    float ss = 0.f;
#pragma unroll
    for (int e = 0; e < 8; ++e) ss += x[e] * x[e];
    ss += shx(ss, 1, w.lane); ss += shx(ss, 2, w.lane); ss += shx(ss, 4, w.lane);
    const float r = 1.0f / sqrtf(ss / 64.0f + EPS);
    const float* wp = (kind == 1 ? kn : qn) + 8 * j; const f32x4 w0 = *(const f32x4*)wp, w1 = *(const f32x4*)(wp + 4);
    y[0] = x[0] * r * w0.x; y[1] = x[1] * r * w0.y; y[2] = x[2] * r * w0.z; y[3] = x[3] * r * w0.w;
    y[4] = x[4] * r * w1.x; y[5] = x[5] * r * w1.y; y[6] = x[6] * r * w1.z; y[7] = x[7] * r * w1.w;
    if (lat) {
      const int pos = (t - TCTX) % DEC_SEQ, a = j >> 2; const f32x4* tb = (const f32x4*)(rope + ((size_t)(pos * 2 + a) * 16 + 8 * (j & 1)) * 2);
      const bool x2side = (j & 2) != 0;
#pragma unroll
      for (int e2 = 0; e2 < 4; ++e2) { const f32x4 cs = tb[e2];
        const float p0 = shx(y[2 * e2], 2, w.lane), p1 = shx(y[2 * e2 + 1], 2, w.lane);
        y[2 * e2] = x2side ? y[2 * e2] * cs.x + p0 * cs.y : y[2 * e2] * cs.x - p0 * cs.y;
        y[2 * e2 + 1] = x2side ? y[2 * e2 + 1] * cs.z + p1 * cs.w : y[2 * e2 + 1] * cs.z - p1 * cs.w; }
    }
    if (kind != 2) *(u32x4*)p = pack8(y);
    if (!lat) {
      if (kind == 1) { float* o = kout + (size_t)t * (nk * 64) + (slot - nq) * 64 + 8 * j; *(f32x4*)o = (f32x4){y[0], y[1], y[2], y[3]}; *(f32x4*)(o + 4) = (f32x4){y[4], y[5], y[6], y[7]}; }
      if (kind == 2) { float* o = vout + (size_t)t * (nv * 64) + (slot - nq - nk) * 64 + 8 * j; *(f32x4*)o = (f32x4){x[0], x[1], x[2], x[3]}; *(f32x4*)(o + 4) = (f32x4){x[4], x[5], x[6], x[7]}; }
    }
  }
}

__device__ __forceinline__ void ph_convgate(const bf16_t* U, const float* cw, const float* cb, bf16_t* G) {
  constexpr int NCG = DFF / 8, RC = 8;
  const int tid0 = (opaque_block() * 512 + opaque_i((int)threadIdx.x)), nth = (int)(gridDim.x * blockDim.x);
  for (int i = tid0; i < (T / RC) * NCG; i += nth) {
    const int rc = i / NCG, cg = i - rc * NCG, r0 = rc * RC; int s0, L; tok_seq(r0, s0, L); const int pos0 = r0 - s0;
    const bool has_prev = pos0 > 0, has_next = pos0 + RC < L;
    u32x4 raw[2][RC + 2];
#pragma unroll
    for (int hf = 0; hf < 2; ++hf) {
      const bf16_t* base = U + (size_t)r0 * DFF2 + hf * DFF + 8 * cg;
      raw[hf][0] = *(const u32x4*)(has_prev ? base - DFF2 : base);
#pragma unroll
      for (int k = 0; k < RC; ++k) raw[hf][k + 1] = *(const u32x4*)(base + (size_t)k * DFF2);
      raw[hf][RC + 1] = *(const u32x4*)(has_next ? base + (size_t)RC * DFF2 : base);
    }
    float w0[2][8], w1[2][8], w2[2][8], bb[2][8];
#pragma unroll
    for (int hf = 0; hf < 2; ++hf) { const int col = hf * DFF + 8 * cg;
#pragma unroll
      for (int e = 0; e < 8; e += 4) { const f32x4 a0 = *(const f32x4*)(cw + col + e), a1 = *(const f32x4*)(cw + DFF2 + col + e), a2 = *(const f32x4*)(cw + 2 * DFF2 + col + e), a3 = *(const f32x4*)(cb + col + e);
#pragma unroll
        for (int q = 0; q < 4; ++q) { w0[hf][e + q] = a0[q]; w1[hf][e + q] = a1[q]; w2[hf][e + q] = a2[q]; bb[hf][e + q] = a3[q]; } } }
    if (!has_prev) { raw[0][0] = (u32x4){0u, 0u, 0u, 0u}; raw[1][0] = (u32x4){0u, 0u, 0u, 0u}; }
    if (!has_next) { raw[0][RC + 1] = (u32x4){0u, 0u, 0u, 0u}; raw[1][RC + 1] = (u32x4){0u, 0u, 0u, 0u}; }
    float up[2][8], uc[2][8], un[2][8];
    unpack8(raw[0][0], up[0]); unpack8(raw[1][0], up[1]); unpack8(raw[0][1], uc[0]); unpack8(raw[1][1], uc[1]);
#pragma unroll
    for (int r = 0; r < RC; ++r) {
      unpack8(raw[0][r + 2], un[0]); unpack8(raw[1][r + 2], un[1]);
      float y[8];
#pragma unroll
      for (int e = 0; e < 8; ++e) {
        const float a = uc[0][e] * w1[0][e] + bb[0][e] + up[0][e] * w0[0][e] + un[0][e] * w2[0][e];
        const float b = uc[1][e] * w1[1][e] + bb[1][e] + up[1][e] * w0[1][e] + un[1][e] * w2[1][e];
        y[e] = a / (1.0f + __expf(-a)) * b;
      }
      *(u32x4*)(G + (size_t)(r0 + r) * DFF + 8 * cg) = pack8(y);
#pragma unroll
      for (int hf = 0; hf < 2; ++hf)
#pragma unroll
        for (int e = 0; e < 8; ++e) { up[hf][e] = uc[hf][e]; uc[hf][e] = un[hf][e]; }
    }
  }
}


__device__ __forceinline__ void ph_conv_fixup(const float* edgebuf, const float* cw, const float* cb, bf16_t* G) {
  const int tid0 = (opaque_block() * 512 + opaque_i((int)threadIdx.x)), nth = (int)(gridDim.x * blockDim.x);
  for (int i = tid0; i < 6 * DFF; i += nth) {
    const int sm = i / DFF, f = i - sm * DFF, tu = (sm / 3) * 4 + (sm % 3), pn = f >> 7, cc = f & 127;
    const float* eu = edgebuf + ((size_t)(tu * (DFF / 128) + pn) * 4) * 256 + cc; const float* el = edgebuf + ((size_t)((tu + 1) * (DFF / 128) + pn) * 4) * 256 + cc;
    float o[2][2];
#pragma unroll
    for (int bj = 0; bj < 2; ++bj) { const int col = bj * DFF + f; const float w0 = cw[col], w1 = cw[DFF2 + col], w2 = cw[2 * DFF2 + col], bb = cb[col];
      const float u254 = eu[2 * 256 + bj * 128], u255 = eu[3 * 256 + bj * 128], l0 = el[0 * 256 + bj * 128], l1 = el[1 * 256 + bj * 128];
      o[0][bj] = u255 * w1 + bb + u254 * w0 + l0 * w2; o[1][bj] = l0 * w1 + bb + u255 * w0 + l1 * w2; }
    const int rowU = TCTX + (tu + 1) * 256 - 1;
    G[(size_t)rowU * DFF + f] = (bf16_t)(pk_bf16(o[0][0] / (1.0f + __expf(-o[0][0])) * o[0][1], 0.f) & 0xffffu);
    G[(size_t)(rowU + 1) * DFF + f] = (bf16_t)(pk_bf16(o[1][0] / (1.0f + __expf(-o[1][0])) * o[1][1], 0.f) & 0xffffu);
  }
}

__device__ __forceinline__ void conv_fixup_unit(const float* edgebuf, const float* cw, const float* cb, bf16_t* G, int pm, int f0, int nf) {
  if (pm * 256 < TCTX) return;
  const int tl = pm - TCTX / 256, tid = opaque_i((int)threadIdx.x);
  const bool up = (tl & 3) != 0, dn = (tl & 3) != 3;
  for (int i = tid; i < nf; i += 512) {
    const int f = f0 + i, pn = f >> 7, cc = f & 127;
    const float* eo = edgebuf + ((size_t)(tl * (DFF / 128) + pn) * 4) * 256 + cc;
    float ga[2], gb[2];
#pragma unroll
    for (int bj = 0; bj < 2; ++bj) { const int col = bj * DFF + f; const float w0 = cw[col], w1 = cw[DFF2 + col], w2 = cw[2 * DFF2 + col], bb = cb[col];
      const float o0 = eo[0 * 256 + bj * 128], o1 = eo[1 * 256 + bj * 128], o254 = eo[2 * 256 + bj * 128], o255 = eo[3 * 256 + bj * 128];
      float pu = 0.f, nd = 0.f;
      if (up) pu = (eo - (size_t)(DFF / 128) * 4 * 256)[3 * 256 + bj * 128];
      if (dn) nd = (eo + (size_t)(DFF / 128) * 4 * 256)[0 * 256 + bj * 128];
      const float c0 = o0 * w1 + bb + pu * w0 + o1 * w2, c255 = o255 * w1 + bb + o254 * w0 + nd * w2;
      if (bj == 0) { ga[0] = c0; ga[1] = c255; } else { gb[0] = c0; gb[1] = c255; } }
    if (up) G[(size_t)(pm * 256) * DFF + f] = (bf16_t)(pk_bf16(ga[0] / (1.0f + __expf(-ga[0])) * gb[0], 0.f) & 0xffffu);
    if (dn) G[(size_t)(pm * 256 + 255) * DFF + f] = (bf16_t)(pk_bf16(ga[1] / (1.0f + __expf(-ga[1])) * gb[1], 0.f) & 0xffffu);
  }
}

__device__ __forceinline__ void transpose_item(const float* W, int K, int N, bf16_t* WT, LAS float* scr, int item, int lane, bool pair_ab = false) {
  const int nblk = N / 32, kb = item / nblk, nb = item % nblk, k0 = 64 * kb, n0 = 32 * nb;
  int r0 = n0; if (pair_ab) { const int half = n0 >= DFF ? 1 : 0, np = n0 - half * DFF; r0 = 256 * (np / 128) + 128 * half + np % 128; }
#pragma unroll 8
  for (int i = 0; i < 32; ++i) { const int kk = 2 * i + (lane >> 5); scr[kk * 33 + (lane & 31)] = W[(size_t)(k0 + kk) * N + n0 + (lane & 31)]; }
  asm volatile("s_waitcnt lgkmcnt(0)" ::: "memory");
  const int c = lane & 7;
#pragma unroll
  for (int j = 0; j < 4; ++j) { const int n = (lane >> 3) + 8 * j; const LAS float* sp = scr + (8 * c) * 33 + n;
    u32x4 o; o.x = pk_bf16(sp[0 * 33], sp[1 * 33]); o.y = pk_bf16(sp[2 * 33], sp[3 * 33]); o.z = pk_bf16(sp[4 * 33], sp[5 * 33]); o.w = pk_bf16(sp[6 * 33], sp[7 * 33]);
    *(u32x4*)(WT + (size_t)(r0 + n) * K + k0 + 8 * c) = o; }
  asm volatile("s_waitcnt lgkmcnt(0)" ::: "memory");
}

__device__ __forceinline__ void ph_prologue(const Params& P, const Ctx& c, LAS unsigned char* lds) {
  const WaveId w = wave_id(); const int tid = opaque_i((int)threadIdx.x);
  {
    LAS float* S = (LAS float*)lds;
    LAS float* red = (LAS float*)(lds + 12288);
    for (int i = tid; i < 3 * D; i += 512) { const int cd = i / D, k = i - cd * D; const float v = cd == 0 ? pin(P, I_CCTX)[k] : pin(P, I_C)[(cd - 1) * D + k]; S[i] = v / (1.0f + expf(-v)); }
    __syncthreads();
    for (int item = opaque_block(); item < 4 * 48; item += (int)gridDim.x) {
      const int l = item / 48, n0 = (item % 48) * 128, h = w.lane >> 5, n4 = w.lane & 31;
      const float* W = pin(P, I_WMOD) + (size_t)l * D * MODW + n0 + 4 * n4;
      f32x4 acc[3] = {{0.f, 0.f, 0.f, 0.f}, {0.f, 0.f, 0.f, 0.f}, {0.f, 0.f, 0.f, 0.f}};
#pragma unroll 8
      for (int i = 0; i < 64; ++i) { const int k = 128 * w.wave + 2 * i + h; const f32x4 wv = *(const f32x4*)(W + (size_t)k * MODW);
        acc[0] += S[k] * wv; acc[1] += S[D + k] * wv; acc[2] += S[2 * D + k] * wv; }
#pragma unroll
      for (int cd = 0; cd < 3; ++cd) { acc[cd].x += shx(acc[cd].x, 32, w.lane); acc[cd].y += shx(acc[cd].y, 32, w.lane); acc[cd].z += shx(acc[cd].z, 32, w.lane); acc[cd].w += shx(acc[cd].w, 32, w.lane); }
      if (h == 0) {
#pragma unroll
        for (int cd = 0; cd < 3; ++cd) *(LAS f32x4*)(red + (w.wave * 3 + cd) * 128 + 4 * n4) = acc[cd]; }
      __syncthreads();
      if (tid < 384) { const int cd = tid >> 7, nn = tid & 127; float sum = pin(P, I_BMOD)[(size_t)l * MODW + n0 + nn];
#pragma unroll
        for (int ww = 0; ww < 8; ++ww) sum += red[(ww * 3 + cd) * 128 + nn];
        c.MOD()[((size_t)l * NCOND + cd) * MODW + n0 + nn] = sum; }
      __syncthreads();
    }
  }
  for (int i = opaque_block() * 512 + tid; i < DEC_SEQ * 32; i += (int)gridDim.x * 512) {
    const int pos = i / 32, a = (i / 16) % 2, f = i % 16;
    const float inv = powf(10000.0f, -(float)(2 * f) / 32.0f), ang = (a == 0 ? (float)(pos / 64) : (float)(pos % 64)) * inv;
    c.ROPE()[2 * i] = cosf(ang); c.ROPE()[2 * i + 1] = sinf(ang);
  }
  __syncthreads();
  {
    LAS float* scr = (LAS float*)(lds + w.wave * 16384);
    constexpr int I_IN = (D / 64) * (DFF2 / 32), I_OUT = (DFF / 64) * (D / 32), I_Q15 = (D / 64) * (1536 / 32), I_Q30 = (D / 64) * (3072 / 32), I_O = (D / 64) * (D / 32), I_P = (256 / 64) * (256 / 32);
    constexpr int NITEMS = 4 * I_IN + 4 * I_OUT + 2 * I_Q15 + I_Q30 + 3 * I_O + 4 * I_P;
    for (int it = w.gw; it < NITEMS; it += w.ngw) {
      int r = it;
      if (r < 4 * I_IN) { const int l = r / I_IN; transpose_item(pin(P, I_FWIN) + (size_t)l * D * DFF2, D, DFF2, c.WinT() + (size_t)l * DFF2 * D, scr, r % I_IN, w.lane, FUSE_CONV != 0); continue; } r -= 4 * I_IN;
      if (r < 4 * I_OUT) { const int l = r / I_OUT; transpose_item(pin(P, I_FWOUT) + (size_t)l * DFF * D, DFF, D, c.WoutT() + (size_t)l * D * DFF, scr, r % I_OUT, w.lane); continue; } r -= 4 * I_OUT;
      if (r < I_Q15) { transpose_item(pin(P, I_GQKV), D, 1536, c.GqkvT(), scr, r, w.lane); continue; } r -= I_Q15;
      if (r < I_Q15) { transpose_item(pin(P, I_WQKV), D, 1536, c.WqkvT(), scr, r, w.lane); continue; } r -= I_Q15;
      if (r < I_Q30) { transpose_item(pin(P, I_DQKV), D, 3072, c.DqkvT(), scr, r, w.lane); continue; } r -= I_Q30;
      if (r < I_O) { transpose_item(pin(P, I_GWO), D, D, c.GwoT(), scr, r, w.lane); continue; } r -= I_O;
      if (r < I_O) { transpose_item(pin(P, I_DWO), D, D, c.DwoT(), scr, r, w.lane); continue; } r -= I_O;
      if (r < I_O) { transpose_item(pin(P, I_WWO), D, D, c.WwoT(), scr, r, w.lane); continue; } r -= I_O;
      { const int g = r / I_P; transpose_item(pin(P, I_POOLW) + g * 256 * 256, 256, 256, c.PoolT() + g * 256 * 256, scr, r % I_P, w.lane); }
    }
  }
  __syncthreads();
}
#endif


#ifndef HOST_EMU
namespace att {
typedef short bf16x8 __attribute__((ext_vector_type(8)));
typedef short s16x4 __attribute__((ext_vector_type(4)));
constexpr float SC = 0.125f * 1.4426950408889634f, LOG2E = 1.4426950408889634f, NEGBIG = -1.0e30f;
constexpr int OFF_K = 0, OFF_V = 32768, OFF_COMB = 73728;
struct Args {
  const bf16_t* QKV; int ld, kcol0, vcol0; const float* ck; const float* cv; int cld; const float* sink;
  const float* lq1; const float* lk1; const float* lq2; const float* lk2; float lam_init; const float* sub_g; bf16_t* O;
};
__device__ __forceinline__ s16x4 tr_read(const LAS unsigned char* p) { return __builtin_bit_cast(s16x4, __builtin_amdgcn_ds_read_tr16_b64_v4i16((LAS s16x4*)p)); }

template <int MODE>
__device__ __forceinline__ void unit(const Args& A, bool lat, int b, int hh, int chunk, float lam, LAS unsigned char* lds) {
  constexpr int KW = MODE == 2 ? 128 : 64, NDB = KW / 16, KROWB = KW * 2, VROWB = KW * 2 + 32, RPU = MODE == 2 ? 64 : 32, CPR = KW / 8, NCH = CPR / 8;
  constexpr int KBUF = 16384, VBUF = 20480;
  const int tid = opaque_i((int)threadIdx.x), lane = tid & 63, wave = __builtin_amdgcn_readfirstlane(tid >> 6), c = lane & 15, g = lane >> 4;
  const int s0 = lat ? TCTX + b * DEC_SEQ : b * SEQ, L = lat ? DEC_SEQ : SEQ, p0 = chunk * RPU;
  const int qpos = p0 + (MODE == 2 ? (wave & 3) * 16 : (wave & 1) * 16) + c;
  const int map = MODE == 2 ? (wave >> 2) : 0;
  const int hcol = MODE == 2 ? hh * 128 + map * 64 : (hh * 4 + (wave >> 1)) * 64;
  const int kcol = A.kcol0 + hh * KW, vcol = A.vcol0 + hh * KW, ccol = hh * KW;
  const int ncache = lat ? PAST / 64 : 0;
  int tlo = 0, thi = L / 64 - 1;
  if (MODE == 1 && lat) { const int lo = p0 - 128 < 0 ? 0 : p0 - 128, hi = p0 + RPU - 1 + 128 > L - 1 ? L - 1 : p0 + RPU - 1 + 128; tlo = lo / 64; thi = hi / 64; }
  const int NT = ncache + (thi - tlo + 1);
  bf16x8 qf[2];
  { const bf16_t* qp = A.QKV + (size_t)(s0 + qpos) * A.ld + hcol + 8 * g; qf[0] = *(const bf16x8*)qp; qf[1] = *(const bf16x8*)(qp + 32); }
  f32x4 o[NDB];
#pragma unroll
  for (int db = 0; db < NDB; ++db) o[db] = (f32x4){0.f, 0.f, 0.f, 0.f};
  float m = NEGBIG, lsum = 0.f;
  f32x4 rk[NCH][2], rv[NCH][2];
  auto load_tile = [&](int t) {
    if (t < ncache) {
#pragma unroll
      for (int i = 0; i < NCH; ++i) { const int id = tid + 512 * i, row = id / CPR, ch = id % CPR; const size_t off = (size_t)(b * PAST + t * 64 + row) * A.cld + ccol + ch * 8;
        rk[i][0] = *(const f32x4*)(A.ck + off); rk[i][1] = *(const f32x4*)(A.ck + off + 4); rv[i][0] = *(const f32x4*)(A.cv + off); rv[i][1] = *(const f32x4*)(A.cv + off + 4); }
    } else {
      const int r0 = s0 + (tlo + t - ncache) * 64;
#pragma unroll
      for (int i = 0; i < NCH; ++i) { const int id = tid + 512 * i, row = id / CPR, ch = id % CPR; const bf16_t* rp = A.QKV + (size_t)(r0 + row) * A.ld + ch * 8;
        rk[i][0] = *(const f32x4*)(rp + kcol); rv[i][0] = *(const f32x4*)(rp + vcol); }
    }
  };
  auto write_tile = [&](int t, int buf) {
    LAS unsigned char* Kb = lds + OFF_K + buf * KBUF; LAS unsigned char* Vb = lds + OFF_V + buf * VBUF;
#pragma unroll
    for (int i = 0; i < NCH; ++i) { const int id = tid + 512 * i, row = id / CPR, ch = id % CPR;
      const int pch = KW == 64 ? (ch ^ ((row >> 1) & 7)) : (ch ^ (row & 15));
      u32x4 kq, vq;
      if (t < ncache) {
        kq.x = pk_bf16(rk[i][0].x, rk[i][0].y); kq.y = pk_bf16(rk[i][0].z, rk[i][0].w); kq.z = pk_bf16(rk[i][1].x, rk[i][1].y); kq.w = pk_bf16(rk[i][1].z, rk[i][1].w);
        vq.x = pk_bf16(rv[i][0].x, rv[i][0].y); vq.y = pk_bf16(rv[i][0].z, rv[i][0].w); vq.z = pk_bf16(rv[i][1].x, rv[i][1].y); vq.w = pk_bf16(rv[i][1].z, rv[i][1].w);
      } else { kq = __builtin_bit_cast(u32x4, rk[i][0]); vq = __builtin_bit_cast(u32x4, rv[i][0]); }
      *(LAS u32x4*)(Kb + row * KROWB + pch * 16) = kq; *(LAS u32x4*)(Vb + row * VROWB + ch * 16) = vq; }
  };
  load_tile(0); write_tile(0, 0); __syncthreads();
  for (int t = 0; t < NT; ++t) {
    const int cur = t & 1;
    if (t + 1 < NT) load_tile(t + 1);
    const LAS unsigned char* Kb = lds + OFF_K + cur * KBUF; const LAS unsigned char* Vb = lds + OFF_V + cur * VBUF;
    f32x4 s[4];
#pragma unroll
    for (int kb = 0; kb < 4; ++kb) { s[kb] = (f32x4){0.f, 0.f, 0.f, 0.f};
#pragma unroll
      for (int ks = 0; ks < 2; ++ks) { const int row = 16 * kb + c, ch = map * 8 + 4 * ks + g, pch = KW == 64 ? (ch ^ ((row >> 1) & 7)) : (ch ^ (row & 15));
        const bf16x8 kf = *(const LAS bf16x8*)(Kb + row * KROWB + pch * 16);
        s[kb] = __builtin_amdgcn_mfma_f32_16x16x32_bf16(kf, qf[ks], s[kb], 0, 0, 0); } }
    const bool band = (MODE == 1) && lat && (t >= ncache); const int tb = (tlo + t - ncache) * 64;
    float mx = NEGBIG;
#pragma unroll
    for (int kb = 0; kb < 4; ++kb)
#pragma unroll
      for (int r = 0; r < 4; ++r) { float v = s[kb][r] * SC;
        if (band) { const int dlt = qpos - (tb + 16 * kb + 4 * g + r); if (dlt > 128 || dlt < -128) v = NEGBIG; }
        s[kb][r] = v; mx = fmaxf(mx, v); }
    mx = fmaxf(mx, shx(mx, 16, lane)); mx = fmaxf(mx, shx(mx, 32, lane));
    const float mn = fmaxf(m, mx), alpha = __builtin_amdgcn_exp2f(m - mn); m = mn;
    float ps = 0.f;
#pragma unroll
    for (int kb = 0; kb < 4; ++kb)
#pragma unroll
      for (int r = 0; r < 4; ++r) { const float p = __builtin_amdgcn_exp2f(s[kb][r] - mn); s[kb][r] = p; ps += p; }
    lsum = lsum * alpha + ps;
#pragma unroll
    for (int db = 0; db < NDB; ++db) o[db] = o[db] * alpha;
    bf16x8 pf[2];
#pragma unroll
    for (int ks = 0; ks < 2; ++ks) { u32x4 pk; pk.x = pk_bf16(s[2 * ks][0], s[2 * ks][1]); pk.y = pk_bf16(s[2 * ks][2], s[2 * ks][3]); pk.z = pk_bf16(s[2 * ks + 1][0], s[2 * ks + 1][1]); pk.w = pk_bf16(s[2 * ks + 1][2], s[2 * ks + 1][3]);
      pf[ks] = __builtin_bit_cast(bf16x8, pk); }
#pragma unroll
    for (int db = 0; db < NDB; ++db)
#pragma unroll
      for (int ks = 0; ks < 2; ++ks) { const LAS unsigned char* vp = Vb + (32 * ks + 4 * g + (c >> 2)) * VROWB + 32 * db + 8 * (c & 3);
        const s16x4 lo = tr_read(vp), hi = tr_read(vp + 16 * VROWB);
        const bf16x8 vt = (bf16x8){lo[0], lo[1], lo[2], lo[3], hi[0], hi[1], hi[2], hi[3]};
        o[db] = __builtin_amdgcn_mfma_f32_16x16x32_bf16(vt, pf[ks], o[db], 0, 0, 0); }
    if (t + 1 < NT) write_tile(t + 1, cur ^ 1);
    __syncthreads();
  }
  lsum += shx(lsum, 16, lane); lsum += shx(lsum, 32, lane);
  if (MODE == 1) lsum += __builtin_amdgcn_exp2f(A.sink[hh * 4 + (wave >> 1)] * LOG2E - m);
  const float rl = 1.0f / lsum;
  if (MODE != 2) {
    bf16_t* op = A.O + (size_t)(s0 + qpos) * D + hcol + 4 * g;
#pragma unroll
    for (int db = 0; db < NDB; ++db) { u32x2 pk; pk.x = pk_bf16(o[db][0] * rl, o[db][1] * rl); pk.y = pk_bf16(o[db][2] * rl, o[db][3] * rl); *(u32x2*)(op + 16 * db) = pk; }
  } else {
    LAS float* comb = (LAS float*)(lds + OFF_COMB);
    const int row = (wave & 3) * 16 + c;
    if (map == 1) {
#pragma unroll
      for (int db = 0; db < NDB; ++db) *(LAS f32x4*)(comb + row * 132 + 16 * db + 4 * g) = o[db] * rl;
    }
    __syncthreads();
    if (map == 0) {
      float ss = 0.f;
#pragma unroll
      for (int db = 0; db < NDB; ++db) { const f32x4 o2 = *(const LAS f32x4*)(comb + row * 132 + 16 * db + 4 * g); o[db] = o[db] * rl - lam * o2;
        ss += (o[db][0] * o[db][0] + o[db][1] * o[db][1]) + (o[db][2] * o[db][2] + o[db][3] * o[db][3]); }
      ss += shx(ss, 16, lane); ss += shx(ss, 32, lane);
      const float rs = (1.0f - A.lam_init) / sqrtf(ss / 128.0f + EPS);
      bf16_t* op = A.O + (size_t)(s0 + qpos) * D + hh * 128 + 4 * g;
#pragma unroll
      for (int db = 0; db < NDB; ++db) { const f32x4 sg = *(const f32x4*)(A.sub_g + 16 * db + 4 * g); u32x2 pk; pk.x = pk_bf16(o[db][0] * rs * sg.x, o[db][1] * rs * sg.y); pk.y = pk_bf16(o[db][2] * rs * sg.z, o[db][3] * rs * sg.w);
        *(u32x2*)(op + 16 * db) = pk; }
    }
    __syncthreads();
  }
}

template <int MODE>
__device__ __forceinline__ void phase(const Args& A, LAS unsigned char* lds) {
  constexpr int NH = MODE == 2 ? 8 : 4, RPU = MODE == 2 ? 64 : 32, CPS_L = DEC_SEQ / RPU, CPS_C = SEQ / RPU, NLAT = DEC_BATCH * NH * CPS_L, NCTX = BATCH * NH * CPS_C;
  float lam = 0.f;
  if (MODE == 2) { const int lane = opaque_i((int)threadIdx.x) & 63; const float d1 = wave_sum(A.lq1[lane] * A.lk1[lane], lane), d2 = wave_sum(A.lq2[lane] * A.lk2[lane], lane); lam = expf(d1) - expf(d2) + A.lam_init; }
  for (int u = opaque_block(); u < NLAT; u += (int)gridDim.x) unit<MODE>(A, true, u / (NH * CPS_L), (u / CPS_L) % NH, u % CPS_L, lam, lds);
  for (int u = opaque_block(); u < NCTX; u += (int)gridDim.x) unit<MODE>(A, false, u / (NH * CPS_C), (u / CPS_C) % NH, u % CPS_C, lam, lds);
}
}
#endif


#ifndef HOST_EMU
#define XB_TMO      128
#define XB_XCNT(j)  (256  + 64 * (j))
#define XB_XSUB(j)  (1280 + 64 * (j))
#define XB_XGEN(j)  (2304 + 64 * (j))
#define XB_TOP      3328
#define XB_TOPGEN   3392
#define XCD_BAR_WORDS 3456
#define XB_SPIN_CAP (1u << 18)

__device__ __forceinline__ unsigned xb_ld(unsigned* p)              { return __hip_atomic_load(p, __ATOMIC_RELAXED, __HIP_MEMORY_SCOPE_AGENT); }
__device__ __forceinline__ unsigned xb_add(unsigned* p, unsigned v) { return __hip_atomic_fetch_add(p, v, __ATOMIC_RELAXED, __HIP_MEMORY_SCOPE_AGENT); }
__device__ __forceinline__ unsigned xb_xcc_id() { return (unsigned)__builtin_amdgcn_s_getreg((3 << 11) | 20) & 0xFu; }
#define XB_SPIN(cond, bar) do { unsigned _sp = 0; while (cond) { __builtin_amdgcn_s_sleep(1); \
    if ((++_sp & 255u) == 0u) { if (xb_ld(&(bar)[XB_TMO])) break; if (_sp > XB_SPIN_CAP) { atomicAdd(&(bar)[XB_TMO], 1u); break; } } } } while (0)

struct XcdBarrier {
    unsigned* bar; unsigned x;
    volatile LAS unsigned* st;
};

__device__ __forceinline__ XcdBarrier xcd_barrier_post(unsigned* bar, volatile LAS unsigned* st) {
    XcdBarrier b; b.bar = bar; b.x = xb_xcc_id(); b.st = st;
    if (threadIdx.x == 0) (void)xb_add(&bar[XB_XCNT(b.x)], 1u);
    return b;
}
__device__ __forceinline__ void xcd_barrier_complete(unsigned* bar, unsigned x, unsigned& nloc, unsigned& nx) {
    const unsigned G = gridDim.x * gridDim.y * gridDim.z;
    unsigned sum, cnt, mine, sp = 0u;
    for (;;) {
        sum = 0u; cnt = 0u; mine = 0u;
#pragma unroll
        for (unsigned j = 0; j < 16; ++j) { const unsigned c = xb_ld(&bar[XB_XCNT(j)]); sum += c; cnt += (c > 0u) ? 1u : 0u; mine = (j == x) ? c : mine; }
        if (sum == G) break;
        __builtin_amdgcn_s_sleep(1);
        if ((++sp & 255u) == 0u) { if (xb_ld(&bar[XB_TMO])) break; if (sp > XB_SPIN_CAP) { atomicAdd(&bar[XB_TMO], 1u); break; } }
    }
    nloc = mine > 0u ? mine : 1u; nx = cnt > 0u ? cnt : 1u;
}

__device__ __forceinline__ void xcd_barrier(const XcdBarrier& b) {
    asm volatile("s_waitcnt vmcnt(0)" ::: "memory");
    __syncthreads();
    if (threadIdx.x == 0) {
        unsigned* bar = b.bar;
        __builtin_amdgcn_s_waitcnt(0);
        unsigned nloc = b.st[0], nx = b.st[1];
        if (nloc == 0u) { xcd_barrier_complete(bar, b.x, nloc, nx); b.st[0] = nloc; b.st[1] = nx; }
        const unsigned old = xb_add(&bar[XB_XSUB(b.x)], 1u);
        const unsigned gen = old / nloc;
        if (old + 1u == (gen + 1u) * nloc) {
            __builtin_amdgcn_fence(__ATOMIC_RELEASE, "agent");
            asm volatile("s_waitcnt vmcnt(0)" ::: "memory");
            const unsigned og = xb_add(&bar[XB_TOP], 1u);
            const unsigned tg = og / nx;
            if (og + 1u == (tg + 1u) * nx) xb_add(&bar[XB_TOPGEN], 1u);
            else XB_SPIN(xb_ld(&bar[XB_TOPGEN]) == tg, bar);
            __builtin_amdgcn_fence(__ATOMIC_ACQUIRE, "agent");
            xb_add(&bar[XB_XGEN(b.x)], 1u);
            asm volatile("s_waitcnt vmcnt(0)" ::: "memory");
        } else {
            XB_SPIN(xb_ld(&bar[XB_XGEN(b.x)]) == gen, bar);
            __builtin_amdgcn_fence(__ATOMIC_ACQUIRE, "agent");
            asm volatile("s_waitcnt vmcnt(0)" ::: "memory");
        }
    }
    __syncthreads();
}
#endif

#ifndef HOST_EMU
constexpr int LDS_BYTES = 147456;
#ifndef FAST_PRO
#define FAST_PRO 1
#endif
#ifndef FAST_NORM
#define FAST_NORM 1
#endif
#ifndef FAST_POOL
#define FAST_POOL 1
#endif
#ifndef FAST_QKPOST
#define FAST_QKPOST 1
#endif
#ifndef FAST_CONV
#define FAST_CONV 1
#endif
#ifndef FAST_ATTN
#define FAST_ATTN 1
#endif
#ifndef REP_GEMM
#define REP_GEMM 0
#endif
#ifndef REP_ATTN
#define REP_ATTN 0
#endif
#ifndef REP_ELEM
#define REP_ELEM 0
#endif
#ifndef REP_PRO
#define REP_PRO 0
#endif
#ifndef REP_SYNC
#define REP_SYNC 0
#endif
#ifndef USE_CG_SYNC
#define USE_CG_SYNC 0
#endif
__global__ void __launch_bounds__(512, 2) mega(Params P) {
  extern __shared__ __attribute__((aligned(16))) unsigned char lds_raw[];
  cg::grid_group grid = cg::this_grid();
  PG8_LAS unsigned char* lds = (PG8_LAS unsigned char*)lds_raw;
  const Ctx c = make_ctx(P);
  volatile LAS unsigned* MISC = (volatile LAS unsigned*)((LAS unsigned char*)lds_raw + 131072 + 320);
  if (threadIdx.x < 32) MISC[threadIdx.x] = 0u;
  __syncthreads();
  { unsigned* b0_ = (unsigned*)(P.ws + WS_CTL); asm volatile("" : "+s"(b0_)); (void)xcd_barrier_post(b0_, MISC + 8); }
#define BAR_NOW() do { XcdBarrier bar_; { unsigned* b0_ = (unsigned*)(P.ws + WS_CTL); asm volatile("" : "+s"(b0_)); bar_.bar = b0_; } bar_.x = xb_xcc_id(); bar_.st = (volatile LAS unsigned*)((LAS unsigned char*)lds_raw + 131072 + 320) + 8; xcd_barrier(bar_); } while (0)
#define GSYNC() do { if (USE_CG_SYNC) grid.sync(); else BAR_NOW(); if (REP_SYNC) { if (USE_CG_SYNC) grid.sync(); else BAR_NOW(); } } while (0)
#define NAIVE(step) do { naive_step((step), P, c); } while (0)
#define GEMM_RUN(step, rep_) do { GemmDesc g; gemm_desc((step), P, c, g); \
    pg8::Gemm gg{g.A, g.Bt, T, g.N, g.K, g.lda, g.ldb, g.a_pn_step, g.ksplit}; pg8::StaticOrder S; S.init(T, g.N, (int)gridDim.x, opaque_block(), g.ksplit); \
    if (g.res) { float* slab_ = (float*)(c.ws_p() + (pend == (const float*)(c.ws_p() + WS_SA) ? WS_SB : WS_SA)); \
      float* xw_ = (rep_) == 0 ? c.X() : (float*)(g.K == DFF ? c.Ub() : c.Gb()); const bool first_ = ((step) == N_PRE + 7); \
      pg8::EpiRes E{xw_, first_ ? pin(P, I_XP) : (const float*)xw_, first_ ? pin(P, I_XS) - (size_t)TCTX * D : (const float*)xw_, MODl, g.gate_chunk, g.colscale, pend, slab_}; pg8::gemm_phase<pg8::EpiRes, pg8::StaticOrder, true, true>(lds, gg, S, E); \
      if ((rep_) == 0) pend = g.ksplit > 1 ? (const float*)slab_ : nullptr; } \
    else { pg8::EpiBf16<0> E{g.C, g.ldc, nullptr, 0, 0, 1.f}; pg8::gemm_phase<pg8::EpiBf16<0>, pg8::StaticOrder, true, true>(lds, gg, S, E); } } while (0)
#define GEMM_STEP(step) do { GEMM_RUN(step, 0); if (REP_GEMM) { __syncthreads(); GEMM_RUN(step, 1); } } while (0)
  const float* pend = nullptr;
  if (FAST_PRO) { for (int rep_ = 0; rep_ < 1 + REP_PRO; ++rep_) ph_prologue(P, c, (LAS unsigned char*)lds_raw); GSYNC(); }
  else { NAIVE(0); GSYNC(); NAIVE(1); GSYNC(); NAIVE(2); GSYNC(); }
#pragma unroll 1
  for (int l = 0; l < 4; ++l) {
    const int s0 = N_PRE + l * STEPS_PER_LAYER;
    const float* MODl = c.MOD() + (size_t)l * NCOND * MODW;
    if (FAST_NORM) { for (int rep_ = 0; rep_ < 1 + REP_ELEM; ++rep_) ph_norm(l == 0 ? pin(P, I_XP) : (const float*)c.X(), l == 0 ? pin(P, I_XS) - (size_t)TCTX * D : (const float*)c.X(), pend, pin(P, I_N1G) + l * D, MODl, 0, 1, c.Hb()); GSYNC(); }
    else { NAIVE(s0 + 0); GSYNC(); NAIVE(s0 + 1); GSYNC(); }
    if (l == 0) {
      if (FAST_POOL) { for (int rep_ = 0; rep_ < 1 + REP_ELEM; ++rep_) ph_pool(c.Hb(), c.PDb()); } else NAIVE(s0 + 2);
      GSYNC();
    } else {
      GEMM_STEP(s0 + 2); GSYNC();
      if (FAST_QKPOST) {
        if (l == 2) ph_qkpost(c.QKVb(), 3072, 16, 16, 16, 1024, 2048, pin(P, I_DQN), pin(P, I_DKN), c.ROPE(), c.o_dk(), c.o_dv());
        else ph_qkpost(c.QKVb(), 1536, 16, 4, 4, 1024, 1280, pin(P, l == 1 ? I_GQN : I_WQN), pin(P, l == 1 ? I_GKN : I_WKN), c.ROPE(), l == 1 ? c.o_gk() : c.o_wk(), l == 1 ? c.o_gv() : c.o_wv());
      } else NAIVE(s0 + 3);
      GSYNC();
      if (FAST_ATTN) {
        const float lam_init = 0.8f - 0.6f * expf(-0.3f * (float)l);
        for (int rep_ = 0; rep_ < 1 + REP_ATTN; ++rep_) {
        if (l == 2) { const att::Args A{c.QKVb(), 3072, 1024, 2048, pin(P, I_CDK), pin(P, I_CDV), 1024, nullptr, pin(P, I_DLQ1), pin(P, I_DLK1), pin(P, I_DLQ2), pin(P, I_DLK2), lam_init, pin(P, I_DSUB), c.Ob()};
          att::phase<2>(A, (LAS unsigned char*)lds_raw); }
        else if (l == 1) { const att::Args A{c.QKVb(), 1536, 1024, 1280, pin(P, I_CGK), pin(P, I_CGV), 256, nullptr, nullptr, nullptr, nullptr, nullptr, 0.f, nullptr, c.Ob()};
          att::phase<0>(A, (LAS unsigned char*)lds_raw); }
        else { const att::Args A{c.QKVb(), 1536, 1024, 1280, pin(P, I_CWK), pin(P, I_CWV), 256, pin(P, I_WSINK), nullptr, nullptr, nullptr, nullptr, 0.f, nullptr, c.Ob()};
          att::phase<1>(A, (LAS unsigned char*)lds_raw); }
        }
        GSYNC();
      } else {
        NAIVE(s0 + 5); GSYNC();
        if (l == 2) { NAIVE(s0 + 6); GSYNC(); }
      }
    }
    GEMM_STEP(s0 + 7); GSYNC();
    if (FAST_NORM) { for (int rep_ = 0; rep_ < 1 + REP_ELEM; ++rep_) ph_norm(c.X(), c.X(), pend, pin(P, I_N2G) + l * D, MODl, 3, 4, c.Hb()); GSYNC(); }
    else { NAIVE(s0 + 8); GSYNC(); NAIVE(s0 + 9); GSYNC(); }
    if (FUSE_CONV) {
      GemmDesc g; gemm_desc(s0 + 10, P, c, g);
      pg8::Gemm gg{g.A, g.Bt, T, g.N, g.K, g.lda, g.ldb, g.a_pn_step, 1}; pg8::StaticOrder S; S.init(T, g.N, (int)gridDim.x, opaque_block(), 1);
      pg8::EpiConv E{c.Gb(), pin(P, I_FCW) + (size_t)l * 3 * DFF2, pin(P, I_FCB) + (size_t)l * DFF2, (float*)(c.ws_p() + WS_EDGE), (PG8_LAS unsigned*)(lds + 131072 + 1024)};
      pg8::gemm_phase<pg8::EpiConv, pg8::StaticOrder, true, true>(lds, gg, S, E);
    } else {
    GEMM_STEP(s0 + 10); GSYNC();
    if (FAST_CONV) { for (int rep_ = 0; rep_ < 1 + REP_ELEM; ++rep_) ph_convgate(c.Ub(), pin(P, I_FCW) + (size_t)l * 3 * DFF2, pin(P, I_FCB) + (size_t)l * DFF2, c.Gb()); } else NAIVE(s0 + 11);
    }
    GSYNC();
    if (FUSE_CONV) {
      GemmDesc g; gemm_desc(s0 + 12, P, c, g); pg8::StaticOrder S; S.init(T, g.N, (int)gridDim.x, opaque_block(), g.ksplit); pg8::Unit u;
      for (int i = 0; S.next(i, u); ++i) conv_fixup_unit((const float*)(c.ws_p() + WS_EDGE), pin(P, I_FCW) + (size_t)l * 3 * DFF2, pin(P, I_FCB) + (size_t)l * DFF2, c.Gb(), u.pm, u.kh * (DFF / g.ksplit), DFF / g.ksplit);
      asm volatile("s_waitcnt vmcnt(0)" ::: "memory"); __syncthreads();
    }
    GEMM_STEP(s0 + 12);
    if (l < 3) GSYNC();
  }
  if (pend) {
    GSYNC();
    const WaveId w = wave_id();
    for (int t = w.gw; t < T; t += w.ngw) { f32x4* xr = (f32x4*)(c.X() + (size_t)t * D) + w.lane; const f32x4* pr = (const f32x4*)(pend + (size_t)t * D) + w.lane;
#pragma unroll
      for (int j = 0; j < 4; ++j) xr[64 * j] = xr[64 * j] + pr[64 * j]; }
  }
}
#endif

extern "C" void kernel_launch(void* const* d_in, const int* in_sizes, int n_in, void* d_out, int out_size, void* d_ws, size_t ws_size,
                              hipStream_t stream) {
  (void)in_sizes; (void)n_in; (void)out_size;
  Params P{};
  for (int i = 0; i < N_IN; ++i) P.in[i] = (const float*)d_in[i];
  P.out = (float*)d_out; P.ws = (unsigned char*)d_ws;
#ifdef HOST_EMU
  for (int step = 0; step < N_STEPS; ++step) { if (step_is_noop(step)) continue; emu_launch(256, 8, [&] { const Ctx c = make_ctx(P); naive_step(step, P, c); }); }
#else
  static int grid_blocks = 0;
  if (!grid_blocks) {
    if (ws_size < WS_END) { fprintf(stderr, "kernel_launch: workspace too small (%zu < %zu)\n", ws_size, (size_t)WS_END); grid_blocks = -1; return; }
    int dev = 0, cus = 0, per_cu = 0;
    (void)hipGetDevice(&dev);
    (void)hipDeviceGetAttribute(&cus, hipDeviceAttributeMultiprocessorCount, dev);
    (void)hipFuncSetAttribute((const void*)mega, hipFuncAttributeMaxDynamicSharedMemorySize, LDS_BYTES);
    (void)hipOccupancyMaxActiveBlocksPerMultiprocessor(&per_cu, mega, 512, LDS_BYTES);
    if (per_cu < 1) { fprintf(stderr, "kernel_launch: occupancy query says %d blocks per CU\n", per_cu); per_cu = 1; }
    if (per_cu > 1) per_cu = 1;
    grid_blocks = cus * per_cu;
  }
  if (grid_blocks < 0) return;
  if (hipMemsetAsync((char*)d_ws + WS_CTL, 0, CTL_ZERO_BYTES, stream) != hipSuccess) { fprintf(stderr, "kernel_launch: hipMemsetAsync of the control words failed\n"); return; }
  void* args[] = {&P};
  hipError_t e = hipLaunchCooperativeKernel((void*)mega, dim3(grid_blocks), dim3(512), args, LDS_BYTES, stream);
  if (e != hipSuccess) fprintf(stderr, "cooperative launch failed: %s (grid %d)\n", hipGetErrorString(e), grid_blocks);
#endif
}
```

Measured before the change: 1.404 ms.

## Use fixed-reference softmax, ping-pong KV prefetch, bf16 split-K slab in attention

Attention softmax no longer tracks a running max. It exponentiates scores against a fixed reference offset, which removes the per-tile max reductions, cross-lane shuffles and output rescaling. The KV tile loop is unrolled into two register sets (A/B) so loads for tile t+2 overlap compute on tile t, with a lighter barrier. The split-K residual partial slab is stored as bf16 instead of fp32, halving its traffic at some precision cost. An optional path (off by default) fuses QK-norm and RoPE into attention. The fixed reference relies on QK-norm keeping logits bounded, and it risks overflow or underflow if scores drift far from that reference.

```diff
diff --git a/kernel.hip b/kernel.hip
--- a/kernel.hip
+++ b/kernel.hip
@@ -9,6 +9,12 @@
 
 #ifndef CFG_BATCH
 #define CFG_BATCH 16
+#endif
+#ifndef ATT_FIXED_REF
+#define ATT_FIXED_REF 1
+#endif
+#ifndef FUSE_QKPOST
+#define FUSE_QKPOST 0
 #endif
 #ifndef FUSE_CONV
 #define FUSE_CONV 1
@@ -268,8 +274,8 @@
 
 struct StaticOrder {
     int nM, nN, nwg, G, c, ks;
-    __host__ __device__ void init(int M, int N, int G_, int c_, int ks_ = 1) { nM = M / BM; nN = (N / BM) * ks_; nwg = nM * nN; G = G_; c = c_; ks = ks_; }
-    __host__ __device__ bool next(int i, Unit& u) const {
+    __host__ __device__ __forceinline__ void init(int M, int N, int G_, int c_, int ks_ = 1) { nM = M / BM; nN = (N / BM) * ks_; nwg = nM * nN; G = G_; c = c_; ks = ks_; }
+    __host__ __device__ __forceinline__ bool next(int i, Unit& u) const {
         const long L = (long)i * G + c; if (L >= nwg) return false;
         int wgid = (int)L; { const int q = nwg / NXCD, r = nwg % NXCD, xcd = wgid % NXCD, off = wgid / NXCD; wgid = (xcd < r ? xcd * (q + 1) : r * (q + 1) + (xcd - r) * q) + off; }
         const int nig = WGM * nN, gid = wgid / nig, fm = gid * WGM, gsz = (nM - fm) < WGM ? (nM - fm) : WGM;
@@ -318,7 +324,7 @@
 
 struct EpiRes {
     static constexpr bool PERM = false, AFTER_DRAIN = false;
-    float* X; const float* Xin_c; const float* Xin_l; const float* MODl; int gate_chunk; const float* colscale; const float* pend; float* slab;
+    float* X; const float* Xin_c; const float* Xin_l; const float* MODl; int gate_chunk; const float* colscale; const bf16_t* pend; bf16_t* slab;
     __device__ __forceinline__ void operator()(const f32x4 (&acc)[2][2][4][2], const Unit& u, int wr, int wc, int fr, int fq) const {
         const int row0 = u.pm * BM + wr * 64 + fr, col0 = u.pn * BM + wc * 32 + 4 * fq;
         const int trow = u.pm * BM; const int cond = trow < TCTX ? 0 : 1 + (trow - TCTX) / DEC_SEQ;
@@ -337,7 +343,7 @@
                 for (int bj = 0; bj < 2; ++bj)
 #pragma unroll
                     for (int n = 0; n < 2; ++n) { f32x4* p = (f32x4*)(X + off + bj * HALF + n * 16); f32x4 v = *(const f32x4*)((trow < TCTX ? Xin_c : Xin_l) + off + bj * HALF + n * 16) + gv[bj][n] * acc[ai][bj][m][n];
-                        if (pend) v = v + *(const f32x4*)(pend + off + bj * HALF + n * 16);
+                        if (pend) { const u32x2v q = *(const u32x2v*)(pend + off + bj * HALF + n * 16); v = v + (f32x4){__uint_as_float(q.x << 16), __uint_as_float(q.x & 0xffff0000u), __uint_as_float(q.y << 16), __uint_as_float(q.y & 0xffff0000u)}; }
                         *p = v; }
                 asm volatile("" ::: "memory"); }
         } else {
@@ -348,7 +354,7 @@
 #pragma unroll
                 for (int bj = 0; bj < 2; ++bj)
 #pragma unroll
-                    for (int n = 0; n < 2; ++n) *(f32x4*)(slab + off + bj * HALF + n * 16) = gv[bj][n] * acc[ai][bj][m][n]; }
+                    for (int n = 0; n < 2; ++n) { const f32x4 v = gv[bj][n] * acc[ai][bj][m][n]; u32x2v q; q.x = cvt_pk_bf16(v[0], v[1]); q.y = cvt_pk_bf16(v[2], v[3]); *(u32x2v*)(slab + off + bj * HALF + n * 16) = q; } }
         }
     }
 };
@@ -715,13 +721,13 @@
 struct WaveId { int lane, wave, gw, ngw; };
 __device__ __forceinline__ WaveId wave_id() { WaveId w; const int tid = opaque_i((int)threadIdx.x); w.lane = tid & 63; w.wave = __builtin_amdgcn_readfirstlane(tid >> 6); w.gw = opaque_block() * 8 + w.wave; w.ngw = (int)gridDim.x * 8; return w; }
 
-__device__ __forceinline__ void ph_norm(const float* Xc, const float* Xl, const float* pend, const float* g, const float* MODl, int sh_chunk, int sc_chunk, bf16_t* Hb) {
+__device__ __forceinline__ void ph_norm(const float* Xc, const float* Xl, const bf16_t* pend, const float* g, const float* MODl, int sh_chunk, int sc_chunk, bf16_t* Hb) {
   const WaveId w = wave_id();
   for (int t = w.gw; t < T; t += w.ngw) {
     const f32x4* xr = (const f32x4*)((t < TCTX ? Xc : Xl) + (size_t)t * D) + w.lane;
     f32x4 v[4]; float ss = 0.f;
 #pragma unroll
-    for (int j = 0; j < 4; ++j) { v[j] = xr[64 * j]; if (pend) v[j] = v[j] + ((const f32x4*)(pend + (size_t)t * D) + w.lane)[64 * j]; ss += (v[j].x * v[j].x + v[j].y * v[j].y) + (v[j].z * v[j].z + v[j].w * v[j].w); }
+    for (int j = 0; j < 4; ++j) { v[j] = xr[64 * j]; if (pend) { const u32x2 q = ((const u32x2*)(pend + (size_t)t * D) + w.lane)[64 * j]; v[j] = v[j] + (f32x4){bf_lo(q.x), bf_hi(q.x), bf_lo(q.y), bf_hi(q.y)}; } ss += (v[j].x * v[j].x + v[j].y * v[j].y) + (v[j].z * v[j].z + v[j].w * v[j].w); }
     const float rstd = 1.0f / sqrtf(wave_sum(ss, w.lane) / (float)D + EPS);
     const float* m = MODl + (size_t)tok_cond(t) * MODW;
     u32x2* o = (u32x2*)(Hb + (size_t)t * D) + w.lane;
@@ -946,11 +952,12 @@
 namespace att {
 typedef short bf16x8 __attribute__((ext_vector_type(8)));
 typedef short s16x4 __attribute__((ext_vector_type(4)));
-constexpr float SC = 0.125f * 1.4426950408889634f, LOG2E = 1.4426950408889634f, NEGBIG = -1.0e30f;
+constexpr float SC = 0.125f * 1.4426950408889634f, LOG2E = 1.4426950408889634f, NEGBIG = -1.0e30f, REF2 = 16.0f;
 constexpr int OFF_K = 0, OFF_V = 32768, OFF_COMB = 73728;
 struct Args {
   const bf16_t* QKV; int ld, kcol0, vcol0; const float* ck; const float* cv; int cld; const float* sink;
   const float* lq1; const float* lk1; const float* lq2; const float* lk2; float lam_init; const float* sub_g; bf16_t* O;
+  const float* qn; const float* kn; const float* rope; float* kout; float* vout;
 };
 __device__ __forceinline__ s16x4 tr_read(const LAS unsigned char* p) { return __builtin_bit_cast(s16x4, __builtin_amdgcn_ds_read_tr16_b64_v4i16((LAS s16x4*)p)); }
 
@@ -970,39 +977,122 @@
   const int NT = ncache + (thi - tlo + 1);
   bf16x8 qf[2];
   { const bf16_t* qp = A.QKV + (size_t)(s0 + qpos) * A.ld + hcol + 8 * g; qf[0] = *(const bf16x8*)qp; qf[1] = *(const bf16x8*)(qp + 32); }
+  if (FUSE_QKPOST) {
+    float x[2][8]; unpack8(__builtin_bit_cast(u32x4, qf[0]), x[0]); unpack8(__builtin_bit_cast(u32x4, qf[1]), x[1]);
+    float ss = 0.f;
+#pragma unroll
+    for (int ks = 0; ks < 2; ++ks)
+#pragma unroll
+      for (int e = 0; e < 8; ++e) ss += x[ks][e] * x[ks][e];
+    ss += shx(ss, 16, lane); ss += shx(ss, 32, lane);
+    const float r = 1.0f / sqrtf(ss / 64.0f + EPS);
+#pragma unroll
+    for (int ks = 0; ks < 2; ++ks) { const f32x4 w0 = *(const f32x4*)(A.qn + 32 * ks + 8 * g), w1 = *(const f32x4*)(A.qn + 32 * ks + 8 * g + 4);
+      x[ks][0] *= r * w0.x; x[ks][1] *= r * w0.y; x[ks][2] *= r * w0.z; x[ks][3] *= r * w0.w; x[ks][4] *= r * w1.x; x[ks][5] *= r * w1.y; x[ks][6] *= r * w1.z; x[ks][7] *= r * w1.w; }
+    if (lat) { const bool x2side = (g & 2) != 0;
+#pragma unroll
+      for (int ks = 0; ks < 2; ++ks) { const f32x4* tb = (const f32x4*)(A.rope + ((size_t)(qpos * 2 + ks) * 16 + 8 * (g & 1)) * 2);
+#pragma unroll
+        for (int e2 = 0; e2 < 4; ++e2) { const f32x4 cs = tb[e2]; const float p0 = shx(x[ks][2 * e2], 32, lane), p1 = shx(x[ks][2 * e2 + 1], 32, lane);
+          x[ks][2 * e2] = x2side ? x[ks][2 * e2] * cs.x + p0 * cs.y : x[ks][2 * e2] * cs.x - p0 * cs.y;
+          x[ks][2 * e2 + 1] = x2side ? x[ks][2 * e2 + 1] * cs.z + p1 * cs.w : x[ks][2 * e2 + 1] * cs.z - p1 * cs.w; } } }
+    qf[0] = __builtin_bit_cast(bf16x8, pack8(x[0])); qf[1] = __builtin_bit_cast(bf16x8, pack8(x[1]));
+  }
   f32x4 o[NDB];
 #pragma unroll
   for (int db = 0; db < NDB; ++db) o[db] = (f32x4){0.f, 0.f, 0.f, 0.f};
   float m = NEGBIG, lsum = 0.f;
-  f32x4 rk[NCH][2], rv[NCH][2];
-  auto load_tile = [&](int t) {
+  f32x4 rkA[NCH][2], rvA[NCH][2], rkB[NCH][2], rvB[NCH][2];
+  auto load_tileA = [&](int t) {
     if (t < ncache) {
 #pragma unroll
       for (int i = 0; i < NCH; ++i) { const int id = tid + 512 * i, row = id / CPR, ch = id % CPR; const size_t off = (size_t)(b * PAST + t * 64 + row) * A.cld + ccol + ch * 8;
-        rk[i][0] = *(const f32x4*)(A.ck + off); rk[i][1] = *(const f32x4*)(A.ck + off + 4); rv[i][0] = *(const f32x4*)(A.cv + off); rv[i][1] = *(const f32x4*)(A.cv + off + 4); }
+        rkA[i][0] = *(const f32x4*)(A.ck + off); rkA[i][1] = *(const f32x4*)(A.ck + off + 4); rvA[i][0] = *(const f32x4*)(A.cv + off); rvA[i][1] = *(const f32x4*)(A.cv + off + 4); }
     } else {
       const int r0 = s0 + (tlo + t - ncache) * 64;
 #pragma unroll
       for (int i = 0; i < NCH; ++i) { const int id = tid + 512 * i, row = id / CPR, ch = id % CPR; const bf16_t* rp = A.QKV + (size_t)(r0 + row) * A.ld + ch * 8;
-        rk[i][0] = *(const f32x4*)(rp + kcol); rv[i][0] = *(const f32x4*)(rp + vcol); }
+        rkA[i][0] = *(const f32x4*)(rp + kcol); rvA[i][0] = *(const f32x4*)(rp + vcol); }
     }
   };
-  auto write_tile = [&](int t, int buf) {
+  auto write_tileA = [&](int t, int buf) {
     LAS unsigned char* Kb = lds + OFF_K + buf * KBUF; LAS unsigned char* Vb = lds + OFF_V + buf * VBUF;
 #pragma unroll
     for (int i = 0; i < NCH; ++i) { const int id = tid + 512 * i, row = id / CPR, ch = id % CPR;
       const int pch = KW == 64 ? (ch ^ ((row >> 1) & 7)) : (ch ^ (row & 15));
       u32x4 kq, vq;
       if (t < ncache) {
-        kq.x = pk_bf16(rk[i][0].x, rk[i][0].y); kq.y = pk_bf16(rk[i][0].z, rk[i][0].w); kq.z = pk_bf16(rk[i][1].x, rk[i][1].y); kq.w = pk_bf16(rk[i][1].z, rk[i][1].w);
-        vq.x = pk_bf16(rv[i][0].x, rv[i][0].y); vq.y = pk_bf16(rv[i][0].z, rv[i][0].w); vq.z = pk_bf16(rv[i][1].x, rv[i][1].y); vq.w = pk_bf16(rv[i][1].z, rv[i][1].w);
-      } else { kq = __builtin_bit_cast(u32x4, rk[i][0]); vq = __builtin_bit_cast(u32x4, rv[i][0]); }
+        kq.x = pk_bf16(rkA[i][0].x, rkA[i][0].y); kq.y = pk_bf16(rkA[i][0].z, rkA[i][0].w); kq.z = pk_bf16(rkA[i][1].x, rkA[i][1].y); kq.w = pk_bf16(rkA[i][1].z, rkA[i][1].w);
+        vq.x = pk_bf16(rvA[i][0].x, rvA[i][0].y); vq.y = pk_bf16(rvA[i][0].z, rvA[i][0].w); vq.z = pk_bf16(rvA[i][1].x, rvA[i][1].y); vq.w = pk_bf16(rvA[i][1].z, rvA[i][1].w);
+      } else { kq = __builtin_bit_cast(u32x4, rkA[i][0]); vq = __builtin_bit_cast(u32x4, rvA[i][0]);
+        if (FUSE_QKPOST) {
+          const int j = ch & 7, kpos = (tlo + t - ncache) * 64 + row;
+          float x[8]; unpack8(kq, x); float ss = 0.f;
+#pragma unroll
+          for (int e = 0; e < 8; ++e) ss += x[e] * x[e];
+          ss += shx(ss, 1, lane); ss += shx(ss, 2, lane); ss += shx(ss, 4, lane);
+          const float r = 1.0f / sqrtf(ss / 64.0f + EPS);
+          const f32x4 w0 = *(const f32x4*)(A.kn + 8 * j), w1 = *(const f32x4*)(A.kn + 8 * j + 4);
+          x[0] *= r * w0.x; x[1] *= r * w0.y; x[2] *= r * w0.z; x[3] *= r * w0.w; x[4] *= r * w1.x; x[5] *= r * w1.y; x[6] *= r * w1.z; x[7] *= r * w1.w;
+          if (lat) { const int a = j >> 2; const f32x4* tb = (const f32x4*)(A.rope + ((size_t)(kpos * 2 + a) * 16 + 8 * (j & 1)) * 2); const bool x2side = (j & 2) != 0;
+#pragma unroll
+            for (int e2 = 0; e2 < 4; ++e2) { const f32x4 cs = tb[e2]; const float p0 = shx(x[2 * e2], 2, lane), p1 = shx(x[2 * e2 + 1], 2, lane);
+              x[2 * e2] = x2side ? x[2 * e2] * cs.x + p0 * cs.y : x[2 * e2] * cs.x - p0 * cs.y;
+              x[2 * e2 + 1] = x2side ? x[2 * e2 + 1] * cs.z + p1 * cs.w : x[2 * e2 + 1] * cs.z - p1 * cs.w; } }
+          kq = pack8(x);
+          if (!lat && kpos >= p0 && kpos < p0 + RPU) {
+            constexpr int KOW = MODE == 2 ? 1024 : 256; const size_t oo = (size_t)(s0 + kpos) * KOW + hh * KW + ch * 8;
+            *(f32x4*)(A.kout + oo) = (f32x4){x[0], x[1], x[2], x[3]}; *(f32x4*)(A.kout + oo + 4) = (f32x4){x[4], x[5], x[6], x[7]};
+            float v[8]; unpack8(vq, v); *(f32x4*)(A.vout + oo) = (f32x4){v[0], v[1], v[2], v[3]}; *(f32x4*)(A.vout + oo + 4) = (f32x4){v[4], v[5], v[6], v[7]}; }
+        } }
       *(LAS u32x4*)(Kb + row * KROWB + pch * 16) = kq; *(LAS u32x4*)(Vb + row * VROWB + ch * 16) = vq; }
   };
-  load_tile(0); write_tile(0, 0); __syncthreads();
-  for (int t = 0; t < NT; ++t) {
-    const int cur = t & 1;
-    if (t + 1 < NT) load_tile(t + 1);
+  auto load_tileB = [&](int t) {
+    if (t < ncache) {
+#pragma unroll
+      for (int i = 0; i < NCH; ++i) { const int id = tid + 512 * i, row = id / CPR, ch = id % CPR; const size_t off = (size_t)(b * PAST + t * 64 + row) * A.cld + ccol + ch * 8;
+        rkB[i][0] = *(const f32x4*)(A.ck + off); rkB[i][1] = *(const f32x4*)(A.ck + off + 4); rvB[i][0] = *(const f32x4*)(A.cv + off); rvB[i][1] = *(const f32x4*)(A.cv + off + 4); }
+    } else {
+      const int r0 = s0 + (tlo + t - ncache) * 64;
+#pragma unroll
+      for (int i = 0; i < NCH; ++i) { const int id = tid + 512 * i, row = id / CPR, ch = id % CPR; const bf16_t* rp = A.QKV + (size_t)(r0 + row) * A.ld + ch * 8;
+        rkB[i][0] = *(const f32x4*)(rp + kcol); rvB[i][0] = *(const f32x4*)(rp + vcol); }
+    }
+  };
+  auto write_tileB = [&](int t, int buf) {
+    LAS unsigned char* Kb = lds + OFF_K + buf * KBUF; LAS unsigned char* Vb = lds + OFF_V + buf * VBUF;
+#pragma unroll
+    for (int i = 0; i < NCH; ++i) { const int id = tid + 512 * i, row = id / CPR, ch = id % CPR;
+      const int pch = KW == 64 ? (ch ^ ((row >> 1) & 7)) : (ch ^ (row & 15));
+      u32x4 kq, vq;
+      if (t < ncache) {
+        kq.x = pk_bf16(rkB[i][0].x, rkB[i][0].y); kq.y = pk_bf16(rkB[i][0].z, rkB[i][0].w); kq.z = pk_bf16(rkB[i][1].x, rkB[i][1].y); kq.w = pk_bf16(rkB[i][1].z, rkB[i][1].w);
+        vq.x = pk_bf16(rvB[i][0].x, rvB[i][0].y); vq.y = pk_bf16(rvB[i][0].z, rvB[i][0].w); vq.z = pk_bf16(rvB[i][1].x, rvB[i][1].y); vq.w = pk_bf16(rvB[i][1].z, rvB[i][1].w);
+      } else { kq = __builtin_bit_cast(u32x4, rkB[i][0]); vq = __builtin_bit_cast(u32x4, rvB[i][0]);
+        if (FUSE_QKPOST) {
+          const int j = ch & 7, kpos = (tlo + t - ncache) * 64 + row;
+          float x[8]; unpack8(kq, x); float ss = 0.f;
+#pragma unroll
+          for (int e = 0; e < 8; ++e) ss += x[e] * x[e];
+          ss += shx(ss, 1, lane); ss += shx(ss, 2, lane); ss += shx(ss, 4, lane);
+          const float r = 1.0f / sqrtf(ss / 64.0f + EPS);
+          const f32x4 w0 = *(const f32x4*)(A.kn + 8 * j), w1 = *(const f32x4*)(A.kn + 8 * j + 4);
+          x[0] *= r * w0.x; x[1] *= r * w0.y; x[2] *= r * w0.z; x[3] *= r * w0.w; x[4] *= r * w1.x; x[5] *= r * w1.y; x[6] *= r * w1.z; x[7] *= r * w1.w;
+          if (lat) { const int a = j >> 2; const f32x4* tb = (const f32x4*)(A.rope + ((size_t)(kpos * 2 + a) * 16 + 8 * (j & 1)) * 2); const bool x2side = (j & 2) != 0;
+#pragma unroll
+            for (int e2 = 0; e2 < 4; ++e2) { const f32x4 cs = tb[e2]; const float p0 = shx(x[2 * e2], 2, lane), p1 = shx(x[2 * e2 + 1], 2, lane);
+              x[2 * e2] = x2side ? x[2 * e2] * cs.x + p0 * cs.y : x[2 * e2] * cs.x - p0 * cs.y;
+              x[2 * e2 + 1] = x2side ? x[2 * e2 + 1] * cs.z + p1 * cs.w : x[2 * e2 + 1] * cs.z - p1 * cs.w; } }
+          kq = pack8(x);
+          if (!lat && kpos >= p0 && kpos < p0 + RPU) {
+            constexpr int KOW = MODE == 2 ? 1024 : 256; const size_t oo = (size_t)(s0 + kpos) * KOW + hh * KW + ch * 8;
+            *(f32x4*)(A.kout + oo) = (f32x4){x[0], x[1], x[2], x[3]}; *(f32x4*)(A.kout + oo + 4) = (f32x4){x[4], x[5], x[6], x[7]};
+            float v[8]; unpack8(vq, v); *(f32x4*)(A.vout + oo) = (f32x4){v[0], v[1], v[2], v[3]}; *(f32x4*)(A.vout + oo + 4) = (f32x4){v[4], v[5], v[6], v[7]}; }
+        } }
+      *(LAS u32x4*)(Kb + row * KROWB + pch * 16) = kq; *(LAS u32x4*)(Vb + row * VROWB + ch * 16) = vq; }
+  };
+#define ATT_BAR() do { asm volatile("s_waitcnt lgkmcnt(0)" ::: "memory"); __builtin_amdgcn_s_barrier(); asm volatile("" ::: "memory"); } while (0)
+  auto compute = [&](int t, int cur) {
     const LAS unsigned char* Kb = lds + OFF_K + cur * KBUF; const LAS unsigned char* Vb = lds + OFF_V + cur * VBUF;
     f32x4 s[4];
 #pragma unroll
@@ -1012,6 +1102,16 @@
         const bf16x8 kf = *(const LAS bf16x8*)(Kb + row * KROWB + pch * 16);
         s[kb] = __builtin_amdgcn_mfma_f32_16x16x32_bf16(kf, qf[ks], s[kb], 0, 0, 0); } }
     const bool band = (MODE == 1) && lat && (t >= ncache); const int tb = (tlo + t - ncache) * 64;
+    float ps = 0.f;
+    if (ATT_FIXED_REF) {
+#pragma unroll
+      for (int kb = 0; kb < 4; ++kb)
+#pragma unroll
+        for (int r = 0; r < 4; ++r) { float p = __builtin_amdgcn_exp2f(s[kb][r] * SC - REF2);
+          if (band) { const int dlt = qpos - (tb + 16 * kb + 4 * g + r); if (dlt > 128 || dlt < -128) p = 0.f; }
+          s[kb][r] = p; ps += p; }
+      lsum += ps;
+    } else {
     float mx = NEGBIG;
 #pragma unroll
     for (int kb = 0; kb < 4; ++kb)
@@ -1021,7 +1121,6 @@
         s[kb][r] = v; mx = fmaxf(mx, v); }
     mx = fmaxf(mx, shx(mx, 16, lane)); mx = fmaxf(mx, shx(mx, 32, lane));
     const float mn = fmaxf(m, mx), alpha = __builtin_amdgcn_exp2f(m - mn); m = mn;
-    float ps = 0.f;
 #pragma unroll
     for (int kb = 0; kb < 4; ++kb)
 #pragma unroll
@@ -1029,6 +1128,7 @@
     lsum = lsum * alpha + ps;
 #pragma unroll
     for (int db = 0; db < NDB; ++db) o[db] = o[db] * alpha;
+    }
     bf16x8 pf[2];
 #pragma unroll
     for (int ks = 0; ks < 2; ++ks) { u32x4 pk; pk.x = pk_bf16(s[2 * ks][0], s[2 * ks][1]); pk.y = pk_bf16(s[2 * ks][2], s[2 * ks][3]); pk.z = pk_bf16(s[2 * ks + 1][0], s[2 * ks + 1][1]); pk.w = pk_bf16(s[2 * ks + 1][2], s[2 * ks + 1][3]);
@@ -1040,11 +1140,22 @@
         const s16x4 lo = tr_read(vp), hi = tr_read(vp + 16 * VROWB);
         const bf16x8 vt = (bf16x8){lo[0], lo[1], lo[2], lo[3], hi[0], hi[1], hi[2], hi[3]};
         o[db] = __builtin_amdgcn_mfma_f32_16x16x32_bf16(vt, pf[ks], o[db], 0, 0, 0); }
-    if (t + 1 < NT) write_tile(t + 1, cur ^ 1);
-    __syncthreads();
+  };
+  load_tileA(0); if (NT > 1) load_tileB(1);
+  write_tileA(0, 0); ATT_BAR();
+  for (int t = 0; t < NT; t += 2) {
+    if (t + 2 < NT) load_tileA(t + 2);
+    compute(t, 0);
+    if (t + 1 < NT) write_tileB(t + 1, 1);
+    ATT_BAR();
+    if (t + 1 >= NT) break;
+    if (t + 3 < NT) load_tileB(t + 3);
+    compute(t + 1, 1);
+    if (t + 2 < NT) write_tileA(t + 2, 0);
+    ATT_BAR();
   }
   lsum += shx(lsum, 16, lane); lsum += shx(lsum, 32, lane);
-  if (MODE == 1) lsum += __builtin_amdgcn_exp2f(A.sink[hh * 4 + (wave >> 1)] * LOG2E - m);
+  if (MODE == 1) lsum += __builtin_amdgcn_exp2f(A.sink[hh * 4 + (wave >> 1)] * LOG2E - (ATT_FIXED_REF ? REF2 : m));
   const float rl = 1.0f / lsum;
   if (MODE != 2) {
     bf16_t* op = A.O + (size_t)(s0 + qpos) * D + hcol + 4 * g;
@@ -1208,13 +1319,13 @@
 #define NAIVE(step) do { naive_step((step), P, c); } while (0)
 #define GEMM_RUN(step, rep_) do { GemmDesc g; gemm_desc((step), P, c, g); \
     pg8::Gemm gg{g.A, g.Bt, T, g.N, g.K, g.lda, g.ldb, g.a_pn_step, g.ksplit}; pg8::StaticOrder S; S.init(T, g.N, (int)gridDim.x, opaque_block(), g.ksplit); \
-    if (g.res) { float* slab_ = (float*)(c.ws_p() + (pend == (const float*)(c.ws_p() + WS_SA) ? WS_SB : WS_SA)); \
+    if (g.res) { bf16_t* slab_ = (bf16_t*)(c.ws_p() + (pend == (const bf16_t*)(c.ws_p() + WS_SA) ? WS_SB : WS_SA)); \
       float* xw_ = (rep_) == 0 ? c.X() : (float*)(g.K == DFF ? c.Ub() : c.Gb()); const bool first_ = ((step) == N_PRE + 7); \
       pg8::EpiRes E{xw_, first_ ? pin(P, I_XP) : (const float*)xw_, first_ ? pin(P, I_XS) - (size_t)TCTX * D : (const float*)xw_, MODl, g.gate_chunk, g.colscale, pend, slab_}; pg8::gemm_phase<pg8::EpiRes, pg8::StaticOrder, true, true>(lds, gg, S, E); \
-      if ((rep_) == 0) pend = g.ksplit > 1 ? (const float*)slab_ : nullptr; } \
+      if ((rep_) == 0) pend = g.ksplit > 1 ? (const bf16_t*)slab_ : nullptr; } \
     else { pg8::EpiBf16<0> E{g.C, g.ldc, nullptr, 0, 0, 1.f}; pg8::gemm_phase<pg8::EpiBf16<0>, pg8::StaticOrder, true, true>(lds, gg, S, E); } } while (0)
 #define GEMM_STEP(step) do { GEMM_RUN(step, 0); if (REP_GEMM) { __syncthreads(); GEMM_RUN(step, 1); } } while (0)
-  const float* pend = nullptr;
+  const bf16_t* pend = nullptr;
   if (FAST_PRO) { for (int rep_ = 0; rep_ < 1 + REP_PRO; ++rep_) ph_prologue(P, c, (LAS unsigned char*)lds_raw); GSYNC(); }
   else { NAIVE(0); GSYNC(); NAIVE(1); GSYNC(); NAIVE(2); GSYNC(); }
 #pragma unroll 1
@@ -1228,19 +1339,20 @@
       GSYNC();
     } else {
       GEMM_STEP(s0 + 2); GSYNC();
-      if (FAST_QKPOST) {
+      if (FUSE_QKPOST) {   }
+      else if (FAST_QKPOST) {
         if (l == 2) ph_qkpost(c.QKVb(), 3072, 16, 16, 16, 1024, 2048, pin(P, I_DQN), pin(P, I_DKN), c.ROPE(), c.o_dk(), c.o_dv());
         else ph_qkpost(c.QKVb(), 1536, 16, 4, 4, 1024, 1280, pin(P, l == 1 ? I_GQN : I_WQN), pin(P, l == 1 ? I_GKN : I_WKN), c.ROPE(), l == 1 ? c.o_gk() : c.o_wk(), l == 1 ? c.o_gv() : c.o_wv());
       } else NAIVE(s0 + 3);
-      GSYNC();
+      if (!FUSE_QKPOST) GSYNC();
       if (FAST_ATTN) {
         const float lam_init = 0.8f - 0.6f * expf(-0.3f * (float)l);
         for (int rep_ = 0; rep_ < 1 + REP_ATTN; ++rep_) {
-        if (l == 2) { const att::Args A{c.QKVb(), 3072, 1024, 2048, pin(P, I_CDK), pin(P, I_CDV), 1024, nullptr, pin(P, I_DLQ1), pin(P, I_DLK1), pin(P, I_DLQ2), pin(P, I_DLK2), lam_init, pin(P, I_DSUB), c.Ob()};
+        if (l == 2) { const att::Args A{c.QKVb(), 3072, 1024, 2048, pin(P, I_CDK), pin(P, I_CDV), 1024, nullptr, pin(P, I_DLQ1), pin(P, I_DLK1), pin(P, I_DLQ2), pin(P, I_DLK2), lam_init, pin(P, I_DSUB), c.Ob(), pin(P, I_DQN), pin(P, I_DKN), c.ROPE(), c.o_dk(), c.o_dv()};
           att::phase<2>(A, (LAS unsigned char*)lds_raw); }
-        else if (l == 1) { const att::Args A{c.QKVb(), 1536, 1024, 1280, pin(P, I_CGK), pin(P, I_CGV), 256, nullptr, nullptr, nullptr, nullptr, nullptr, 0.f, nullptr, c.Ob()};
+        else if (l == 1) { const att::Args A{c.QKVb(), 1536, 1024, 1280, pin(P, I_CGK), pin(P, I_CGV), 256, nullptr, nullptr, nullptr, nullptr, nullptr, 0.f, nullptr, c.Ob(), pin(P, I_GQN), pin(P, I_GKN), c.ROPE(), c.o_gk(), c.o_gv()};
           att::phase<0>(A, (LAS unsigned char*)lds_raw); }
-        else { const att::Args A{c.QKVb(), 1536, 1024, 1280, pin(P, I_CWK), pin(P, I_CWV), 256, pin(P, I_WSINK), nullptr, nullptr, nullptr, nullptr, 0.f, nullptr, c.Ob()};
+        else { const att::Args A{c.QKVb(), 1536, 1024, 1280, pin(P, I_CWK), pin(P, I_CWV), 256, pin(P, I_WSINK), nullptr, nullptr, nullptr, nullptr, 0.f, nullptr, c.Ob(), pin(P, I_WQN), pin(P, I_WKN), c.ROPE(), c.o_wk(), c.o_wv()};
           att::phase<1>(A, (LAS unsigned char*)lds_raw); }
         }
         GSYNC();
@@ -1273,9 +1385,9 @@
   if (pend) {
     GSYNC();
     const WaveId w = wave_id();
-    for (int t = w.gw; t < T; t += w.ngw) { f32x4* xr = (f32x4*)(c.X() + (size_t)t * D) + w.lane; const f32x4* pr = (const f32x4*)(pend + (size_t)t * D) + w.lane;
-#pragma unroll
-      for (int j = 0; j < 4; ++j) xr[64 * j] = xr[64 * j] + pr[64 * j]; }
+    for (int t = w.gw; t < T; t += w.ngw) { f32x4* xr = (f32x4*)(c.X() + (size_t)t * D) + w.lane; const u32x2* pr = (const u32x2*)(pend + (size_t)t * D) + w.lane;
+#pragma unroll
+      for (int j = 0; j < 4; ++j) { const u32x2 q = pr[64 * j]; xr[64 * j] = xr[64 * j] + (f32x4){bf_lo(q.x), bf_hi(q.x), bf_lo(q.y), bf_hi(q.y)}; } }
   }
 }
 #endif
```

New measurement: 1.368 ms. 1.03x faster.
